# Kernel optimization log

Measured on AMD Instinct MI355X. Metric: run time of the kernel, lower is better.

## Reference

```python
"""Two-layer hybrid streaming-encoder trunk (chunk-causal, CHUNK = 64 frames).

Layer 0 (even): pre-RMSNorm -> one combined input projection split between
  A: multi-scale retention (RetNet, chunkwise-recurrent form, rotary q/k, per-head
     exponential decay, per-head RMS group norm, swish output gate)
  B: chunked spatial gating unit (gMLP): u * (W_s v + b) over windows of 128 frames,
     W_s block-lower-triangular at 64-frame chunk granularity, 4 channel groups
  -> concat -> one output projection -> residual; pre-RMSNorm -> SwiGLU FFN -> residual.
Layer 1 (odd): pre-RMSNorm -> one combined input projection split between
  C: HGRN2 gated linear recurrence with state expansion (chunkwise form), per-layer
     learned lower bound on the forget gate, RMS group norm + swish output gate
  D: DSA sparse attention: lightning indexer selects k = min(256, L/4) admissible keys,
     selected keys of a shared MLA-style latent are gathered; QK-norm; T5 relative bias
  -> concat -> one output projection -> residual; pre-RMSNorm -> SwiGLU FFN -> residual.

Input  x: (BATCH, SEQ, D_MODEL) float32.  Output: (BATCH, SEQ, D_MODEL).
"""
import math
import jax
import jax.numpy as jnp
from jax import lax
import numpy as np

D_MODEL = 2048
BATCH = 2
SEQ = 4096
DEPTH = 2

CHUNK = 64
EPS = 1e-6
MIX_WIDTH = D_MODEL
GROUP_WIDTH = MIX_WIDTH // 2

RET_HEADS = 4
RET_DK = GROUP_WIDTH // RET_HEADS
RET_DV = GROUP_WIDTH // RET_HEADS
ROPE_BASE = 10000.0
SGU_WINDOW = 128
SGU_GROUPS = 4
SGU_DG = GROUP_WIDTH // SGU_GROUPS
HG_HEADS = 8
HG_DK = GROUP_WIDTH // HG_HEADS
HG_DV = GROUP_WIDTH // HG_HEADS
DSA_HEADS = 8
DSA_DV = GROUP_WIDTH // DSA_HEADS
DSA_Q_RANK = 384
DSA_KV_RANK = 256
IDX_HEADS = 16
IDX_DIM = 64
TOPK_MAX = 256
Q_BLOCK = 128
REL_BUCKETS = 32
REL_MAX_DIST = 256
D_FF = ((-(-8 * D_MODEL // 3)) + 255) // 256 * 256

EVEN_IN = 4 * GROUP_WIDTH + 2 * GROUP_WIDTH
ODD_IN = 4 * GROUP_WIDTH + DSA_Q_RANK + DSA_KV_RANK + IDX_DIM + IDX_HEADS


F32 = jnp.float32


def rms_norm(x, g=None):
    xf = x.astype(F32)
    y = xf * lax.rsqrt(jnp.mean(xf * xf, axis=-1, keepdims=True) + EPS)
    if g is not None:
        y = y * g.astype(F32)
    return y.astype(x.dtype)


def layer_norm(x, g, b):
    xf = x.astype(F32)
    mu = jnp.mean(xf, axis=-1, keepdims=True)
    var = jnp.mean(jnp.square(xf - mu), axis=-1, keepdims=True)
    return ((xf - mu) * lax.rsqrt(var + EPS) * g.astype(F32) + b.astype(F32)).astype(x.dtype)


def rotary(x, pos):
    d = x.shape[-1]
    inv = ROPE_BASE ** (-jnp.arange(0, d, 2, dtype=F32) / d)
    ang = pos.astype(F32)[:, None] * inv[None, :]
    cos = jnp.cos(ang)[None, :, None, :]
    sin = jnp.sin(ang)[None, :, None, :]
    xf = x.astype(F32)
    x1, x2 = xf[..., : d // 2], xf[..., d // 2:]
    return jnp.concatenate([x1 * cos - x2 * sin, x1 * sin + x2 * cos], axis=-1)


def to_chunks(t, nc):
    b, s, h, d = t.shape
    return t.astype(F32).reshape(b, nc, CHUNK, h, d).transpose(1, 0, 3, 2, 4)


def from_chunks(t):
    nc, b, h, c, d = t.shape
    return t.transpose(1, 0, 3, 2, 4).reshape(b, nc * c, h, d)


def retention(q, k, v):
    """Chunkwise multi-scale retention. q,k: [B,S,H,dk] (rotated), v: [B,S,H,dv].
    Decay gamma^(n-m) across chunks, gamma^|n-m| inside a chunk (chunk-causal)."""
    b, s, h, dk = q.shape
    nc = s // CHUNK
    log_gamma = jnp.log(1.0 - 2.0 ** (-5.0 - jnp.arange(h, dtype=F32)))
    qc = to_chunks(q, nc)
    kc = to_chunks(k * (dk ** -0.5), nc)
    vc = to_chunks(v, nc)
    pos = jnp.arange(CHUNK, dtype=F32)
    d_intra = jnp.exp(log_gamma[:, None, None] * jnp.abs(pos[:, None] - pos[None, :]))
    scores = jnp.einsum('nbhid,nbhjd->nbhij', qc, kc) * d_intra[None, None]
    intra = jnp.einsum('nbhij,nbhje->nbhie', scores, vc)
    xi = jnp.exp(log_gamma[:, None] * (pos + 1.0))[None, :, :, None]
    zeta = jnp.exp(log_gamma[:, None] * (CHUNK - 1.0 - pos))[None, :, :, None]
    g_chunk = jnp.exp(log_gamma * CHUNK)[None, :, None, None]

    def step(state, inp):
        qi, ki, vi = inp
        cross = jnp.einsum('bhid,bhde->bhie', qi, state) * xi
        state = state * g_chunk + jnp.einsum('bhjd,bhje->bhde', ki * zeta, vi)
        return state, cross

    s0 = jnp.zeros((b, h, dk, v.shape[-1]), F32)
    _, cross = lax.scan(step, s0, (qc, kc, vc))
    return from_chunks(intra + cross)


def spatial_gating(u, v, ln_g, ln_b, w_s, b_s):
    """gMLP spatial gating over windows of SGU_WINDOW frames, SGU_GROUPS channel groups.
    u, v: [B,S,GROUP_WIDTH]; w_s: [G,W,W]; b_s: [G,W]."""
    b, s, _ = v.shape
    v = layer_norm(v, ln_g, ln_b).astype(F32)
    ch = jnp.arange(SGU_WINDOW) // CHUNK
    mask = ch[None, :] <= ch[:, None]
    w = jnp.where(mask[None], w_s.astype(F32), 0.0)
    vw = v.reshape(b, s // SGU_WINDOW, SGU_WINDOW, SGU_GROUPS, SGU_DG)
    mixed = jnp.einsum('gij,bnjgc->bnigc', w, vw) + b_s.astype(F32).T[None, None, :, :, None]
    return u.astype(F32) * mixed.reshape(b, s, GROUP_WIDTH)


def hgrn2(q, f_logits, i, lower_bound):
    """Chunkwise HGRN2. q,f_logits: [B,S,H,dk], i: [B,S,H,dv], lower_bound: [H*dk].
    S_t = diag(f_t) S_{t-1} + (1-f_t) i_t^T,  o_t = S_t^T q_t  (per-frame causal)."""
    b, s, h, dk = q.shape
    nc = s // CHUNK
    lb = lower_bound.astype(F32).reshape(h, dk)
    f = lb + (1.0 - lb) * jax.nn.sigmoid(f_logits.astype(F32))
    log_f = jnp.log(f)
    k = 1.0 - f
    qa = jax.nn.silu(q.astype(F32))
    qc, kc, lfc, vc = to_chunks(qa, nc), to_chunks(k, nc), to_chunks(log_f, nc), to_chunks(i, nc)
    causal = jnp.tril(jnp.ones((CHUNK, CHUNK), dtype=bool))

    def step(state, inp):
        qi, ki, lfi, vi = inp
        bcum = jnp.cumsum(lfi, axis=2)
        diff = bcum[:, :, :, None, :] - bcum[:, :, None, :, :]
        decay = jnp.exp(jnp.where(causal[:, :, None], diff, -jnp.inf))
        attn = jnp.einsum('bhtd,bhsd,bhtsd->bhts', qi, ki, decay)
        intra = jnp.einsum('bhts,bhse->bhte', attn, vi)
        cross = jnp.einsum('bhtd,bhde->bhte', qi * jnp.exp(bcum), state)
        blast = bcum[:, :, -1, :]
        state = state * jnp.exp(blast)[..., None] + jnp.einsum(
            'bhsd,bhse->bhde', ki * jnp.exp(blast[:, :, None, :] - bcum), vi)
        return state, intra + cross

    s0 = jnp.zeros((b, h, dk, i.shape[-1]), F32)
    _, out = lax.scan(step, s0, (qc, kc, lfc, vc))
    return from_chunks(out)


def rel_bucket(rel):
    """T5 bidirectional bucket of rel = key_pos - query_pos (int32)."""
    nb = REL_BUCKETS // 2
    max_exact = nb // 2
    ret = jnp.where(rel > 0, nb, 0)
    n = jnp.abs(rel)
    nf = jnp.maximum(n, 1).astype(F32)
    large = max_exact + (jnp.log(nf / max_exact) / math.log(REL_MAX_DIST / max_exact)
                         * (nb - max_exact)).astype(jnp.int32)
    large = jnp.minimum(large, nb - 1)
    return ret + jnp.where(n < max_exact, n, large)


def dsa_attention(c_q, c_kv, k_idx, w_idx, cq_g, ckv_g, w_uq, qn_g, w_qidx, w_uv, rel_bias):
    """DSA: lightning-indexer top-k key selection + gathered attention over a shared latent.
    c_q: [B,S,Rq], c_kv: [B,S,Rkv], k_idx: [B,S,IDX_DIM], w_idx: [B,S,IDX_HEADS]."""
    b, s, _ = c_q.shape
    n_blk = s // Q_BLOCK
    k_sel = min(TOPK_MAX, s // 4)
    cq = rms_norm(c_q, cq_g).astype(F32)
    q = (cq @ w_uq.astype(F32)).reshape(b, s, DSA_HEADS, DSA_KV_RANK)
    q = rms_norm(q, qn_g)
    kv = rms_norm(c_kv, ckv_g).astype(F32)
    q_idx = (cq @ w_qidx.astype(F32)).reshape(b, s, IDX_HEADS, IDX_DIM)
    kix = k_idx.astype(F32)
    w_h = w_idx.astype(F32) * (IDX_HEADS ** -0.5)
    key_chunk = jnp.arange(s, dtype=jnp.int32) // CHUNK

    def blocks(t):
        return t.reshape((b, n_blk, Q_BLOCK) + t.shape[2:]).swapaxes(0, 1)

    def one_block(inp):
        qb, qib, wb, blk = inp
        t = blk * Q_BLOCK + jnp.arange(Q_BLOCK, dtype=jnp.int32)
        sc = jnp.einsum('bqhd,bsd->bqhs', qib, kix) * (IDX_DIM ** -0.5)
        sc = jnp.einsum('bqh,bqhs->bqs', wb, jax.nn.relu(sc))
        admissible = key_chunk[None, :] <= (t // CHUNK)[:, None]
        sc = jnp.where(admissible[None], sc, -jnp.inf)
        _, idx = lax.top_k(sc, k_sel)
        valid = (idx // CHUNK) <= (t // CHUNK)[None, :, None]
        kv_sel = jnp.take_along_axis(kv, idx.reshape(b, -1)[..., None], axis=1)
        kv_sel = kv_sel.reshape(b, Q_BLOCK, k_sel, DSA_KV_RANK)
        logits = jnp.einsum('bqhr,bqkr->bqhk', qb.astype(F32), kv_sel) * (DSA_KV_RANK ** -0.5)
        bias = rel_bias.astype(F32)[rel_bucket(idx - t[None, :, None])]
        logits = logits + bias.transpose(0, 1, 3, 2)
        logits = jnp.where(valid[:, :, None, :], logits, -jnp.inf)
        p = jax.nn.softmax(logits, axis=-1)
        return jnp.einsum('bqhk,bqkr->bqhr', p, kv_sel)

    o = lax.map(one_block, (blocks(q), blocks(q_idx), blocks(w_h), jnp.arange(n_blk, dtype=jnp.int32)))
    o = o.swapaxes(0, 1).reshape(b, s, DSA_HEADS, DSA_KV_RANK)
    return jnp.einsum('bshr,hrd->bshd', o, w_uv.astype(F32)).reshape(b, s, GROUP_WIDTH)


def even_mixer(h, pos, w_in, w_out, sgu_ln_g, sgu_ln_b, sgu_w_s, sgu_b_s):
    b, s, _ = h.shape
    z = h @ w_in
    q, k, v, g, u, vs = jnp.split(z, 6, axis=-1)
    q = rotary(q.reshape(b, s, RET_HEADS, RET_DK), pos)
    k = rotary(k.reshape(b, s, RET_HEADS, RET_DK), pos)
    ret = retention(q, k, v.reshape(b, s, RET_HEADS, RET_DV))
    ret = rms_norm(ret).reshape(b, s, GROUP_WIDTH) * jax.nn.silu(g.astype(F32))
    sgu = spatial_gating(jax.nn.gelu(u, approximate=False), jax.nn.gelu(vs, approximate=False),
                         sgu_ln_g, sgu_ln_b, sgu_w_s, sgu_b_s)
    mixed = jnp.concatenate([ret.astype(h.dtype), sgu.astype(h.dtype)], axis=-1)
    return mixed @ w_out


def odd_mixer(h, lb, w_in, w_out, hgrn_norm_g, cq_g, ckv_g, w_uq, qn_g, w_qidx, w_uv, rel_bias):
    b, s, _ = h.shape
    z = h @ w_in
    offs = [int(o) for o in np.cumsum([GROUP_WIDTH] * 4 + [DSA_Q_RANK, DSA_KV_RANK, IDX_DIM])]
    hq, hf, hi, hg, c_q, c_kv, k_idx, w_idx = jnp.split(z, offs, axis=-1)
    hg_out = hgrn2(hq.reshape(b, s, HG_HEADS, HG_DK), hf.reshape(b, s, HG_HEADS, HG_DK),
                   hi.reshape(b, s, HG_HEADS, HG_DV), lb)
    hg_out = rms_norm(hg_out, hgrn_norm_g.reshape(HG_HEADS, HG_DV)).reshape(b, s, GROUP_WIDTH)
    hg_out = hg_out * jax.nn.silu(hg.astype(F32))
    attn = dsa_attention(c_q, c_kv, k_idx, w_idx, cq_g, ckv_g, w_uq, qn_g, w_qidx, w_uv, rel_bias)
    mixed = jnp.concatenate([hg_out.astype(h.dtype), attn.astype(h.dtype)], axis=-1)
    return mixed @ w_out


def swiglu(h, wg, wu, wd):
    return (jax.nn.silu(h @ wg) * (h @ wu)) @ wd


def setup_inputs(seed: int = 0) -> dict:
    key = jax.random.key(seed)
    ks = iter(jax.random.split(key, 32))
    n_even = (DEPTH + 1) // 2
    n_odd = DEPTH // 2

    def nrm(shape, scale):
        return jax.random.normal(next(ks), shape, F32) * scale

    def gain(shape):
        return 1.0 + 0.01 * jax.random.normal(next(ks), shape, F32)

    return {
        "x": nrm((BATCH, SEQ, D_MODEL), 1.0),
        "ln_mix_g": gain((DEPTH, D_MODEL)),
        "ln_ffn_g": gain((DEPTH, D_MODEL)),
        "w_ffn_gate": nrm((DEPTH, D_MODEL, D_FF), D_MODEL ** -0.5),
        "w_ffn_up": nrm((DEPTH, D_MODEL, D_FF), D_MODEL ** -0.5),
        "w_ffn_down": nrm((DEPTH, D_FF, D_MODEL), D_FF ** -0.5),
        "rel_bias": nrm((REL_BUCKETS, DSA_HEADS), 0.2),
        "ev_w_in": nrm((n_even, D_MODEL, EVEN_IN), D_MODEL ** -0.5),
        "ev_w_out": nrm((n_even, MIX_WIDTH, D_MODEL), MIX_WIDTH ** -0.5),
        "sgu_ln_g": gain((n_even, GROUP_WIDTH)),
        "sgu_ln_b": nrm((n_even, GROUP_WIDTH), 0.01),
        "sgu_w_s": nrm((n_even, SGU_GROUPS, SGU_WINDOW, SGU_WINDOW), SGU_WINDOW ** -0.5),
        "sgu_b_s": gain((n_even, SGU_GROUPS, SGU_WINDOW)),
        "od_w_in": nrm((n_odd, D_MODEL, ODD_IN), D_MODEL ** -0.5),
        "od_w_out": nrm((n_odd, MIX_WIDTH, D_MODEL), MIX_WIDTH ** -0.5),
        "hgrn_lb": nrm((DEPTH, GROUP_WIDTH), 0.1),
        "hgrn_norm_g": gain((n_odd, GROUP_WIDTH)),
        "dsa_cq_g": gain((n_odd, DSA_Q_RANK)),
        "dsa_ckv_g": gain((n_odd, DSA_KV_RANK)),
        "dsa_w_uq": nrm((n_odd, DSA_Q_RANK, DSA_HEADS * DSA_KV_RANK), DSA_Q_RANK ** -0.5),
        "dsa_qnorm_g": gain((n_odd, DSA_KV_RANK)),
        "dsa_w_qidx": nrm((n_odd, DSA_Q_RANK, IDX_HEADS * IDX_DIM), DSA_Q_RANK ** -0.5),
        "dsa_w_uv": nrm((n_odd, DSA_HEADS, DSA_KV_RANK, DSA_DV), DSA_KV_RANK ** -0.5),
    }


def reference(x, ln_mix_g, ln_ffn_g, w_ffn_gate, w_ffn_up, w_ffn_down, rel_bias,
              ev_w_in, ev_w_out, sgu_ln_g, sgu_ln_b, sgu_w_s, sgu_b_s,
              od_w_in, od_w_out, hgrn_lb, hgrn_norm_g, dsa_cq_g, dsa_ckv_g,
              dsa_w_uq, dsa_qnorm_g, dsa_w_qidx, dsa_w_uv):
    s = x.shape[1]
    pos = jnp.arange(s, dtype=jnp.int32)
    lb_soft = jax.nn.softmax(hgrn_lb.astype(F32), axis=0)
    lb_layers = jnp.cumsum(lb_soft, axis=0) - lb_soft[0]
    for layer in range(DEPTH):
        h = rms_norm(x, ln_mix_g[layer])
        j = layer // 2
        if layer % 2 == 0:
            mix = even_mixer(h, pos, ev_w_in[j], ev_w_out[j], sgu_ln_g[j], sgu_ln_b[j],
                             sgu_w_s[j], sgu_b_s[j])
        else:
            mix = odd_mixer(h, lb_layers[layer], od_w_in[j], od_w_out[j], hgrn_norm_g[j],
                            dsa_cq_g[j], dsa_ckv_g[j], dsa_w_uq[j], dsa_qnorm_g[j],
                            dsa_w_qidx[j], dsa_w_uv[j], rel_bias)
        x = x + mix.astype(x.dtype)
        h = rms_norm(x, ln_ffn_g[layer])
        x = x + swiglu(h, w_ffn_gate[layer], w_ffn_up[layer], w_ffn_down[layer]).astype(x.dtype)
    return x
```

## Files before the change

### kernel.hip

```cpp
#include <hip/hip_runtime.h>
#include <hip/hip_cooperative_groups.h>
#include <cstdio>
#include <cstdint>
namespace cg = cooperative_groups;

#define LAS __attribute__((address_space(3)))
typedef unsigned short bf16;
typedef short bf16x8 __attribute__((ext_vector_type(8)));
typedef float f32x2 __attribute__((ext_vector_type(2)));
typedef float f32x4 __attribute__((ext_vector_type(4)));
typedef float f32x16 __attribute__((ext_vector_type(16)));
typedef unsigned u32x2 __attribute__((ext_vector_type(2)));
typedef unsigned u32x4 __attribute__((ext_vector_type(4)));

constexpr int BATCH = 2, SEQ = 4096, DM = 2048, M = BATCH * SEQ, FF = 5632;
constexpr int EVEN_IN = 6144, ODD_IN = 4816, ODD_PAD = 4864;
constexpr float EPS = 1e-6f;
constexpr int Z1_HQ = 0, Z1_HF = 1024, Z1_HI = 2048, Z1_HGATE = 3072, Z1_CQ = 4096, Z1_CKV = 4480, Z1_KIDX = 4736, Z1_WIDX = 4800;

__device__ __forceinline__ unsigned f2bf(float f) { unsigned u = __float_as_uint(f); return (u + 0x7fffu + ((u >> 16) & 1u)) >> 16; }
typedef __bf16 bf16x2_t __attribute__((ext_vector_type(2)));
__device__ __forceinline__ unsigned pk2(float lo, float hi) { const f32x2 v = {lo, hi}; const bf16x2_t b = __builtin_convertvector(v, bf16x2_t); return __builtin_bit_cast(unsigned, b); }
__device__ __forceinline__ bf16 f2bf1(float f) { return (bf16)(pk2(f, 0.f) & 0xffffu); }
__device__ __forceinline__ float bflo(unsigned w) { return __uint_as_float(w << 16); }
__device__ __forceinline__ float bfhi(unsigned w) { return __uint_as_float(w & 0xffff0000u); }
__device__ __forceinline__ float bf2f(bf16 b) { return __uint_as_float(((unsigned)b) << 16); }
template <int CTRL> __device__ __forceinline__ float dpp_f(float x) { return __builtin_bit_cast(float, __builtin_amdgcn_update_dpp(0, __builtin_bit_cast(int, x), CTRL, 0xF, 0xF, true)); }
__device__ __forceinline__ float row_sum8(float x) { x += dpp_f<0xB1>(x); x += dpp_f<0x4E>(x); x += dpp_f<0x141>(x); return x; }
__device__ __forceinline__ float row_sum16(float x) { x = row_sum8(x); x += dpp_f<0x140>(x); return x; }
__device__ __forceinline__ float row_max16(float x) { x = fmaxf(x, dpp_f<0xB1>(x)); x = fmaxf(x, dpp_f<0x4E>(x)); x = fmaxf(x, dpp_f<0x141>(x)); x = fmaxf(x, dpp_f<0x140>(x)); return x; }
__device__ __forceinline__ float rdlane(float x, int l) { return __builtin_bit_cast(float, __builtin_amdgcn_readlane(__builtin_bit_cast(int, x), l)); }
__device__ __forceinline__ float wave_sum(float v) { v = row_sum16(v); return (rdlane(v, 0) + rdlane(v, 16)) + (rdlane(v, 32) + rdlane(v, 48)); }
__device__ __forceinline__ float wave_max(float v) { v = row_max16(v); return fmaxf(fmaxf(rdlane(v, 0), rdlane(v, 16)), fmaxf(rdlane(v, 32), rdlane(v, 48))); }
__device__ __forceinline__ float sigmoidf_(float x) { return 1.0f / (1.0f + __expf(-x)); }
__device__ __forceinline__ float siluf_(float x) { return x / (1.0f + __expf(-x)); }
#define LDS_WAIT() asm volatile("s_waitcnt lgkmcnt(0)" ::: "memory")
#define LDS_BAR() do { asm volatile("s_waitcnt lgkmcnt(0)" ::: "memory"); __builtin_amdgcn_s_barrier(); asm volatile("" ::: "memory"); } while (0)

#ifndef PG8_WGM
#define PG8_WGM 2
#endif
namespace pg8 {
constexpr int BM = 256, BK = 64, HALF = 128, HTB = HALF * BK * 2  , STAGE_BYTES = 8 * HTB, NXCD = 8, WGM = PG8_WGM;

__host__ __device__ __forceinline__ int lds_byte(int r, int c) { const int st = (r >> 4) * 2 + (c >> 5), rr = r & 15, cc = c & 31, ob = rr * 64 + cc * 2; return st * 1024 + (ob ^ (((ob >> 9) & 1) << 5)); }
__host__ __device__ __forceinline__ void stage_rc(int b, int& R, int& C) { const int st = b / 1024, sb = b % 1024, swz = sb ^ (((sb >> 9) & 1) << 5); R = (st >> 1) * 16 + swz / 64; C = (st & 1) * 32 + (swz % 64) / 2; }
__host__ __device__ __forceinline__ int perm32(int rho) { const int n = rho >> 4, i = rho & 15; return 8 * (i >> 2) + 4 * n + (i & 3); }

struct Unit { int pm, pn, half; };
struct Gemm { const bf16* A; const bf16* Bt; int M, N, K, lda, ldb; };

struct StaticOrder {
    int nM, nN, nwg, G, c, wgm;
    __host__ __device__ void init(int M_, int N_, int G_, int c_, int wgm_ = WGM) { nM = M_ / BM; nN = N_ / BM; nwg = nM * nN; G = G_; c = c_; wgm = wgm_; }
    __host__ __device__ bool next(int i, Unit& u) const {
        if (c < 0) return false;
        const int base = i * G, rem = nwg - base; if (rem <= 0) return false;
        long L; u.half = -1;
        if (rem >= G || 2 * rem > G) { L = (long)base + c; if (L >= nwg) return false; }
        else { if (c >= 2 * rem) return false; L = (long)base + (c >> 1); u.half = c & 1; }
        int wgid = (int)L;
#ifndef PG8_NO_XCD_REMAP
        { const int q = nwg / NXCD, r = nwg % NXCD, xcd = wgid % NXCD, off = wgid / NXCD; wgid = (xcd < r ? xcd * (q + 1) : r * (q + 1) + (xcd - r) * q) + off; }
#endif
        const int nig = wgm * nN, gid = wgid / nig, fm = gid * wgm, gsz = (nM - fm) < wgm ? (nM - fm) : wgm;
        u.pm = fm + ((wgid % nig) % gsz); u.pn = (wgid % nig) / gsz; return true;
    }
};

__device__ __forceinline__ unsigned cvt_pk_bf16(float lo, float hi) { return pk2(lo, hi); }
__device__ __forceinline__ f32x2 gelu_pk(f32x2 v) {
    const f32x2 av = __builtin_elementwise_abs(v), d = av * 0.2316418882f + 1.0f;
    f32x2 t; t.x = __builtin_amdgcn_rcpf(d.x); t.y = __builtin_amdgcn_rcpf(d.y);
    f32x2 q = t * 0.5307027145f + (-0.7265760135f); q = q * t + 0.7107068705f; q = q * t + (-0.142248368f); q = q * t + 0.127414796f; q = q * t;
    const f32x2 s = (v * v) * (-0.72134752044f);
    f32x2 e; e.x = __builtin_amdgcn_exp2f(s.x); e.y = __builtin_amdgcn_exp2f(s.y);
    const f32x2 m = v * (q * e), r = v - m;
    f32x2 o; o.x = v.x < 0.f ? m.x : r.x; o.y = v.y < 0.f ? m.y : r.y; return o;
}

struct EpiBf16 {
    static constexpr bool PERM = true;
    bf16* O0; int ld0; bf16* O1; int ld1; int split_pn; int gelu_pn; const float* ssq;
    __device__ __forceinline__ void operator()(const f32x4 (&acc)[2][2][4][2], const Unit& u, int wr, int wc, int fr, int fq) const {
        const int row0 = u.pm * BM + wr * 64 + fr;
        bf16* base = O0; int ldc = ld0; int colt = u.pn * BM;
        if (u.pn >= split_pn) { base = O1; ldc = ld1; colt = (u.pn - split_pn) * BM; }
        const bool act = u.pn >= gelu_pn;
        const int col0 = colt + wc * 32 + 8 * fq;
#pragma unroll
        for (int ai = 0; ai < 2; ++ai) { if (u.half >= 0 && u.half != ai) continue;
#pragma unroll
            for (int m = 0; m < 4; ++m) { const int row = row0 + ai * HALF + m * 16; bf16* rowp = base + (size_t)row * ldc + col0;
                const float rs = ssq ? __builtin_amdgcn_rsqf(ssq[row] * (1.0f / 2048.0f) + 1e-6f) : 1.0f;
#pragma unroll
                for (int bj = 0; bj < 2; ++bj) { f32x4 v0 = acc[ai][bj][m][0] * rs, v1 = acc[ai][bj][m][1] * rs;
                    if (act) { f32x2 a = gelu_pk((f32x2){v0[0], v0[1]}), b = gelu_pk((f32x2){v0[2], v0[3]}), c = gelu_pk((f32x2){v1[0], v1[1]}), d = gelu_pk((f32x2){v1[2], v1[3]});
                        v0 = (f32x4){a.x, a.y, b.x, b.y}; v1 = (f32x4){c.x, c.y, d.x, d.y}; }
                    u32x4 w; w.x = cvt_pk_bf16(v0[0], v0[1]); w.y = cvt_pk_bf16(v0[2], v0[3]); w.z = cvt_pk_bf16(v1[0], v1[1]); w.w = cvt_pk_bf16(v1[2], v1[3]);
                    *(u32x4*)(rowp + bj * HALF) = w; } } }
    }
};
struct EpiRes {
    static constexpr bool PERM = true;
    const float* base; float* out; int ldc; bf16* xb; float* ssq;
    __device__ __forceinline__ void operator()(const f32x4 (&acc)[2][2][4][2], const Unit& u, int wr, int wc, int fr, int fq) const {
        const int row0 = u.pm * BM + wr * 64 + fr, col0 = u.pn * BM + wc * 32 + 8 * fq;
#pragma unroll
        for (int ai = 0; ai < 2; ++ai) { if (u.half >= 0 && u.half != ai) continue;
#pragma unroll
            for (int m = 0; m < 4; ++m) { const int row = row0 + ai * HALF + m * 16; const size_t off = (size_t)row * ldc + col0; float sq = 0.f;
#pragma unroll
                for (int bj = 0; bj < 2; ++bj) { const f32x4 b0 = *(const f32x4*)(base + off + bj * HALF), b1 = *(const f32x4*)(base + off + bj * HALF + 4);
                    const f32x4 v0 = b0 + acc[ai][bj][m][0], v1 = b1 + acc[ai][bj][m][1];
                    *(f32x4*)(out + off + bj * HALF) = v0; *(f32x4*)(out + off + bj * HALF + 4) = v1;
                    if (xb) { u32x4 w; w.x = cvt_pk_bf16(v0[0], v0[1]); w.y = cvt_pk_bf16(v0[2], v0[3]); w.z = cvt_pk_bf16(v1[0], v1[1]); w.w = cvt_pk_bf16(v1[2], v1[3]); *(u32x4*)(xb + off + bj * HALF) = w;
                        sq += ((v0[0] * v0[0] + v0[1] * v0[1]) + (v0[2] * v0[2] + v0[3] * v0[3])) + ((v1[0] * v1[0] + v1[1] * v1[1]) + (v1[2] * v1[2] + v1[3] * v1[3])); } }
                if (xb) { sq += __shfl_xor(sq, 16); sq += __shfl_xor(sq, 32); if (fq == 0) atomicAdd(ssq + row, sq); }
                asm volatile("" ::: "memory"); } }
    }
};
struct EpiSwiglu {
    static constexpr bool PERM = true;
    bf16* O; int ldc; const float* ssq;
    __device__ __forceinline__ void operator()(const f32x4 (&acc)[2][2][4][2], const Unit& u, int wr, int wc, int fr, int fq) const {
        const int row0 = u.pm * BM + wr * 64 + fr, col0 = u.pn * HALF + wc * 32 + 8 * fq;
#pragma unroll
        for (int ai = 0; ai < 2; ++ai) { if (u.half >= 0 && u.half != ai) continue;
#pragma unroll
            for (int m = 0; m < 4; ++m) { const int row = row0 + ai * HALF + m * 16; bf16* rowp = O + (size_t)row * ldc + col0;
                const float rs = __builtin_amdgcn_rsqf(ssq[row] * (1.0f / 2048.0f) + 1e-6f);
                float r[8];
#pragma unroll
                for (int n = 0; n < 2; ++n)
#pragma unroll
                    for (int j = 0; j < 4; ++j) { const float g = acc[ai][0][m][n][j] * rs, up = acc[ai][1][m][n][j] * rs; r[4 * n + j] = g * __builtin_amdgcn_rcpf(1.0f + __expf(-g)) * up; }
                u32x4 w; w.x = cvt_pk_bf16(r[0], r[1]); w.y = cvt_pk_bf16(r[2], r[3]); w.z = cvt_pk_bf16(r[4], r[5]); w.w = cvt_pk_bf16(r[6], r[7]);
                *(u32x4*)rowp = w; } }
    }
};

template <class Epi, bool ALIGN_EPI, bool SP2>
__device__ __forceinline__ void gemm_phase(LAS unsigned char* lds, const Gemm g, const StaticOrder& S, const Epi& E) {
    const int tid = threadIdx.x, wid = __builtin_amdgcn_readfirstlane(tid >> 6), lane = tid & 63, wr = wid >> 2, wc = wid & 3, fr = lane & 15, fq = lane >> 4;
    const int K = g.K, nt = K / BK;
    unsigned voffA[2], voffB[2];
#pragma unroll
    for (int i = 0; i < 2; ++i) { int R, C; stage_rc(tid * 16 + i * 8192, R, C); const int Rb = Epi::PERM ? ((R & ~31) + perm32(R & 31)) : R;
        voffA[i] = (unsigned)(R * g.lda + C) * 2u; voffB[i] = (unsigned)(Rb * g.ldb + C) * 2u; }
    const size_t kstep = (size_t)(BK * 2);
    const size_t hstepA = (size_t)HALF * g.lda * 2, hstepB = (size_t)HALF * g.ldb * 2;
    const size_t tstepA = 2 * hstepA, tstepB = 2 * hstepB;
    const unsigned ldsw = (unsigned)wid * 1024u;
    const int aoff = lds_byte(wr * 64 + fr, fq * 8), boff = lds_byte(wc * 32 + fr, fq * 8);
#define PG8_SA(b, h) (((b) * 2 + (h)) * HTB)
#define PG8_SB(b, h) ((4 + (b) * 2 + (h)) * HTB)
#define PG8_STAGE(bufoff, gbase, voff) do { _Pragma("unroll") for (int _i = 0; _i < 2; ++_i) \
        __builtin_amdgcn_global_load_lds((const unsigned*)((const char*)(gbase) + (voff)[_i]), (LAS unsigned*)(lds + (bufoff) + ldsw + _i * 8192), 16, 0, 0); } while (0)
#define PG8_LDA(dst, b, h) do { _Pragma("unroll") for (int m = 0; m < 4; ++m) _Pragma("unroll") for (int k = 0; k < 2; ++k) dst[m][k] = *(const LAS bf16x8*)(lds + PG8_SA(b, h) + aoff + m * 2048 + k * 1024); } while (0)
#define PG8_LDB(dst, b, h) do { _Pragma("unroll") for (int n = 0; n < 2; ++n) _Pragma("unroll") for (int k = 0; k < 2; ++k) dst[n][k] = *(const LAS bf16x8*)(lds + PG8_SB(b, h) + boff + n * 2048 + k * 1024); } while (0)
#define PG8_MMA(ai, bj, At, Bt) do { __builtin_amdgcn_s_setprio(1); _Pragma("unroll") for (int m = 0; m < 4; ++m) _Pragma("unroll") for (int n = 0; n < 2; ++n) _Pragma("unroll") for (int k = 0; k < 2; ++k) \
        acc[ai][bj][m][n] = __builtin_amdgcn_mfma_f32_16x16x32_bf16(Bt[n][k], At[m][k], acc[ai][bj][m][n], 0, 0, 0); __builtin_amdgcn_s_setprio(0); } while (0)
#define PG8_WAIT_V(n) asm volatile("s_waitcnt vmcnt(" #n ")" ::: "memory")
#define PG8_WAIT_L(n) asm volatile("s_waitcnt lgkmcnt(" #n ")" ::: "memory")
#define PG8_BAR __builtin_amdgcn_s_barrier()
#define PG8_SCHED __builtin_amdgcn_sched_barrier(0)
    Unit cur, nxt; int ui = 0;
    if (!S.next(0, cur)) return;
    f32x4 acc[2][2][4][2];
#pragma unroll
    for (int a = 0; a < 2; ++a)
#pragma unroll
        for (int b = 0; b < 2; ++b)
#pragma unroll
            for (int m = 0; m < 4; ++m)
#pragma unroll
                for (int n = 0; n < 2; ++n) acc[a][b][m][n] = (f32x4){0.f, 0.f, 0.f, 0.f};
    bf16x8 At[4][2], B0[2][2], B1[2][2];
    const char* cA = (const char*)g.A + (size_t)cur.pm * tstepA; const char* cB = (const char*)g.Bt + (size_t)cur.pn * tstepB;
    if constexpr (SP2) {
        PG8_STAGE(PG8_SB(0, 0), cB, voffB); PG8_STAGE(PG8_SB(0, 1), cB + hstepB, voffB); PG8_STAGE(PG8_SA(0, 0), cA, voffA); PG8_STAGE(PG8_SA(0, 1), cA + hstepA, voffA);
        if (wr == 1) PG8_BAR;
        PG8_WAIT_V(2); PG8_BAR;
        PG8_STAGE(PG8_SB(1, 0), cB + kstep, voffB); PG8_STAGE(PG8_SA(1, 0), cA + kstep, voffA); PG8_STAGE(PG8_SB(1, 1), cB + hstepB + kstep, voffB);
        PG8_WAIT_V(6); PG8_BAR;
    } else {
        PG8_STAGE(PG8_SB(0, 0), cB, voffB); PG8_STAGE(PG8_SA(0, 0), cA, voffA); PG8_STAGE(PG8_SB(0, 1), cB + hstepB, voffB); PG8_STAGE(PG8_SA(0, 1), cA + hstepA, voffA);
        if (wr == 1) PG8_BAR;
        PG8_WAIT_V(4); PG8_BAR;
        PG8_STAGE(PG8_SB(1, 0), cB + kstep, voffB); PG8_STAGE(PG8_SA(1, 0), cA + kstep, voffA); PG8_STAGE(PG8_SB(1, 1), cB + hstepB + kstep, voffB);
        PG8_WAIT_V(6); PG8_BAR;
    }
    for (;;) {
        const bool has_next = S.next(ui + 1, nxt);
        const char* nA = has_next ? (const char*)g.A + (size_t)nxt.pm * tstepA : cA; const char* nB = has_next ? (const char*)g.Bt + (size_t)nxt.pn * tstepB : cB;
        const int uh = cur.half;
#define PG8_MMF0(At, B0, B1) do { PG8_MMA(0, 0, At, B0); PG8_MMA(0, 1, At, B1); } while (0)
#define PG8_MMF1(At, B0, B1) do { PG8_MMA(1, 0, At, B0); PG8_MMA(1, 1, At, B1); } while (0)
#define PG8_MMN(At, B0, B1) do { } while (0)
#define PG8_KLOOP(MM0, MM1) \
        for (int t = 0; t < nt; t += 2) { \
            const bool last = (t == nt - 2); \
            const char* a1 = cA + (size_t)(t + 1) * kstep; \
            const char* a2 = last ? nA : cA + (size_t)(t + 2) * kstep; const char* b2 = last ? nB : cB + (size_t)(t + 2) * kstep; \
            const char* a3 = a2 + kstep; const char* b3 = b2 + kstep; \
            if constexpr (SP2) { \
            PG8_LDB(B0, 0, 0); PG8_LDB(B1, 0, 1); PG8_SCHED; PG8_LDA(At, 0, 0); PG8_STAGE(PG8_SA(1, 1), a1 + hstepA, voffA); \
            PG8_WAIT_V(8); PG8_WAIT_L(0); PG8_BAR; MM0(At, B0, B1); PG8_BAR; PG8_SCHED; \
            PG8_LDA(At, 0, 1); PG8_STAGE(PG8_SB(0, 0), b2, voffB); PG8_STAGE(PG8_SB(0, 1), b2 + hstepB, voffB); PG8_STAGE(PG8_SA(0, 0), a2, voffA); \
            PG8_WAIT_V(8); PG8_WAIT_L(0); PG8_BAR; MM1(At, B0, B1); PG8_BAR; PG8_SCHED; \
            PG8_LDB(B0, 1, 0); PG8_LDB(B1, 1, 1); PG8_SCHED; PG8_LDA(At, 1, 0); PG8_STAGE(PG8_SA(0, 1), a2 + hstepA, voffA); \
            PG8_WAIT_V(8); PG8_WAIT_L(0); PG8_BAR; MM0(At, B0, B1); PG8_BAR; PG8_SCHED; \
            PG8_LDA(At, 1, 1); PG8_STAGE(PG8_SB(1, 0), b3, voffB); PG8_STAGE(PG8_SB(1, 1), b3 + hstepB, voffB); PG8_STAGE(PG8_SA(1, 0), a3, voffA); \
            PG8_WAIT_V(8); PG8_WAIT_L(0); PG8_BAR; MM1(At, B0, B1); PG8_BAR; PG8_SCHED; \
            } else { \
            PG8_LDB(B0, 0, 0); PG8_SCHED; PG8_LDA(At, 0, 0); PG8_STAGE(PG8_SA(1, 1), a1 + hstepA, voffA); \
            PG8_WAIT_L(8); PG8_BAR; PG8_WAIT_L(0); PG8_MMA(0, 0, At, B0); PG8_BAR; PG8_SCHED; \
            PG8_LDB(B1, 0, 1); PG8_STAGE(PG8_SB(0, 0), b2, voffB); \
            PG8_BAR; PG8_WAIT_L(0); PG8_MMA(0, 1, At, B1); PG8_BAR; \
            PG8_LDA(At, 0, 1); PG8_STAGE(PG8_SA(0, 0), a2, voffA); \
            PG8_BAR; PG8_WAIT_L(0); PG8_MMA(1, 0, At, B0); PG8_BAR; PG8_SCHED; \
            PG8_STAGE(PG8_SB(0, 1), b2 + hstepB, voffB); \
            PG8_WAIT_V(6); PG8_BAR; PG8_MMA(1, 1, At, B1); PG8_BAR; \
            PG8_LDB(B0, 1, 0); PG8_SCHED; PG8_LDA(At, 1, 0); PG8_STAGE(PG8_SA(0, 1), a2 + hstepA, voffA); \
            PG8_WAIT_L(8); PG8_BAR; PG8_WAIT_L(0); PG8_MMA(0, 0, At, B0); PG8_BAR; PG8_SCHED; \
            PG8_LDB(B1, 1, 1); PG8_STAGE(PG8_SB(1, 0), b3, voffB); \
            PG8_BAR; PG8_WAIT_L(0); PG8_MMA(0, 1, At, B1); PG8_BAR; \
            PG8_LDA(At, 1, 1); PG8_STAGE(PG8_SA(1, 0), a3, voffA); \
            PG8_BAR; PG8_WAIT_L(0); PG8_MMA(1, 0, At, B0); PG8_BAR; PG8_SCHED; \
            PG8_STAGE(PG8_SB(1, 1), b3 + hstepB, voffB); \
            PG8_WAIT_V(6); PG8_BAR; PG8_MMA(1, 1, At, B1); PG8_BAR; \
            } \
        }
        if (uh < 0) { PG8_KLOOP(PG8_MMF0, PG8_MMF1) } else if (uh == 0) { PG8_KLOOP(PG8_MMF0, PG8_MMN) } else { PG8_KLOOP(PG8_MMN, PG8_MMF1) }
#undef PG8_KLOOP
#undef PG8_MMF0
#undef PG8_MMF1
#undef PG8_MMN
        if constexpr (ALIGN_EPI) { if (wr == 0) PG8_BAR; }
        E(acc, cur, wr, wc, fr, fq);
        if (!has_next) break;
#pragma unroll
        for (int a = 0; a < 2; ++a)
#pragma unroll
            for (int b = 0; b < 2; ++b)
#pragma unroll
                for (int m = 0; m < 4; ++m)
#pragma unroll
                    for (int n = 0; n < 2; ++n) acc[a][b][m][n] = (f32x4){0.f, 0.f, 0.f, 0.f};
        cur = nxt; cA = nA; cB = nB; ++ui;
        if constexpr (ALIGN_EPI) { if (wr == 1) PG8_BAR; }
    }
    PG8_WAIT_V(0);
    if constexpr (!ALIGN_EPI) { if (wr == 0) PG8_BAR; }
    PG8_BAR;
#undef PG8_SA
#undef PG8_SB
#undef PG8_STAGE
#undef PG8_LDA
#undef PG8_LDB
#undef PG8_MMA
#undef PG8_WAIT_V
#undef PG8_WAIT_L
#undef PG8_BAR
#undef PG8_SCHED
}
}

constexpr size_t SZ_WIN0 = (size_t)EVEN_IN * DM * 2, SZ_WOUT0 = (size_t)DM * DM * 2, SZ_WGU = (size_t)2 * FF * DM * 2, SZ_WD = (size_t)DM * FF * 2;
constexpr size_t SZ_WIN1 = (size_t)ODD_PAD * DM * 2, SZ_WOUT1 = (size_t)DM * DM * 2, SZ_WDSA = (size_t)3072 * 384 * 2, SZ_WUVT = (size_t)8 * 128 * 256 * 2;
constexpr size_t WS_CTL = 0, CTL_BYTES = 1u << 20, WS_BAR = WS_CTL + 896 * 1024, BAR_BYTES = 16384, WS_SSQ = WS_CTL + 512 * 1024, WS_QCNT = WS_CTL + 640 * 1024;
constexpr size_t WS_WIN1 = WS_CTL + CTL_BYTES, WS_WOUT1 = WS_WIN1 + SZ_WIN1, WS_WGU1 = WS_WOUT1 + SZ_WOUT1, WS_WD1 = WS_WGU1 + SZ_WGU, WS_WDSA = WS_WD1 + SZ_WD;
constexpr size_t WS_WUVT = WS_WDSA + SZ_WDSA;
constexpr size_t WS_B = WS_WUVT + SZ_WUVT;
constexpr size_t WS_WIN0 = WS_B, WS_WOUT0 = WS_WIN0 + SZ_WIN0, WS_WGU0 = WS_WOUT0 + SZ_WOUT0, WS_WD0 = WS_WGU0 + SZ_WGU, WS_B_END = WS_WD0 + SZ_WD;
constexpr size_t WS_MIX1 = WS_B, WS_QRAW = WS_MIX1 + (size_t)M * 2048 * 2, WS_QI = WS_QRAW + (size_t)M * 2048 * 2;
static_assert(WS_QI + (size_t)M * 1024 * 2 <= WS_B_END, "layer-1 overlay fits in the layer-0 weight region");
constexpr size_t WS_XN = WS_B_END;
constexpr size_t WS_Z = WS_XN + (size_t)M * DM * 2;
constexpr size_t WS_X1 = WS_Z + (size_t)M * EVEN_IN * 2;
constexpr size_t WS_RAW = WS_X1 + (size_t)M * DM * 4;
constexpr size_t WS_MIX0 = WS_RAW + (size_t)M * 1024 * 2;
constexpr size_t WS_KVN = WS_MIX0, WS_SEL = WS_KVN + (size_t)M * 256 * 2, WS_NSEL = WS_SEL + (size_t)M * 256 * 2, WS_MSCQ = WS_NSEL + (size_t)M * 4;
constexpr size_t WS_ROPE = WS_MIX0 + (size_t)M * DM * 2;
constexpr size_t WS_END = WS_ROPE + (size_t)2 * SEQ * 128 * 4;
static_assert(WS_MSCQ + (size_t)M * 4 <= WS_ROPE, "layer-1 small buffers fit in MIX0");
static_assert(WS_END <= 473360896ull, "workspace map exceeds the guaranteed d_ws size");

constexpr int LDS_BYTES = 163840;
constexpr int NPHASES = 17;

struct Args {
    const float* in[23];
    float* out; unsigned char* ws;
    int ph_lo, ph_hi, flags, pad;
};
enum { I_X = 0, I_LN_MIX, I_LN_FFN, I_WG, I_WU, I_WD, I_RELB, I_EV_WIN, I_EV_WOUT, I_SGU_LNG, I_SGU_LNB, I_SGU_WS, I_SGU_BS, I_OD_WIN, I_OD_WOUT, I_HG_LB, I_HG_NG,
       I_CQ_G, I_CKV_G, I_W_UQ, I_QN_G, I_W_QIDX, I_W_UV };

__device__ __forceinline__ f32x4 mma_tile(const LAS bf16* A, int lda, const LAS bf16* B, int ldb, int ksteps, f32x4 acc, int r, int g) {
    const LAS bf16* pa = A + r * lda + g * 8; const LAS bf16* pb = B + r * ldb + g * 8;
    for (int s = 0; s < ksteps; ++s) {
        const bf16x8 a = *(const LAS bf16x8*)(pa + s * 32); const bf16x8 b = *(const LAS bf16x8*)(pb + s * 32);
        acc = __builtin_amdgcn_mfma_f32_16x16x32_bf16(a, b, acc, 0, 0, 0);
    }
    return acc;
}


#define XB_TMO      128
#define XB_XCNT(j)  (256  + 64 * (j))
#define XB_XSUB(j)  (1280 + 64 * (j))
#define XB_XGEN(j)  (2304 + 64 * (j))
#define XB_TOP      3328
#define XB_TOPGEN   3392
#define XCD_BAR_WORDS 3456
#define XB_SPIN_CAP (1u << 20)
__device__ __forceinline__ unsigned xb_ld(unsigned* p)              { return __hip_atomic_load(p, __ATOMIC_RELAXED, __HIP_MEMORY_SCOPE_AGENT); }
__device__ __forceinline__ unsigned xb_add(unsigned* p, unsigned v) { return __hip_atomic_fetch_add(p, v, __ATOMIC_RELAXED, __HIP_MEMORY_SCOPE_AGENT); }
__device__ __forceinline__ unsigned xb_xcc_id() { return (unsigned)__builtin_amdgcn_s_getreg((3 << 11) | 20) & 0xFu; }
#define XB_SPIN(cond, bar) do { unsigned _sp = 0; while (cond) { __builtin_amdgcn_s_sleep(1); \
    if ((++_sp & 255u) == 0u) { if (xb_ld(&(bar)[XB_TMO])) break; if (_sp > XB_SPIN_CAP) { atomicAdd(&(bar)[XB_TMO], 1u); break; } } } } while (0)
struct XcdBarrier { unsigned* bar; unsigned x; volatile LAS unsigned* st; };
__device__ __forceinline__ XcdBarrier xcd_barrier_post(unsigned* bar, volatile LAS unsigned* st) {
    XcdBarrier b; b.bar = bar; b.x = xb_xcc_id(); b.st = st;
    if (threadIdx.x == 0) (void)xb_add(&bar[XB_XCNT(b.x)], 1u);
    return b;
}
__device__ __forceinline__ void xcd_barrier_complete(unsigned* bar, unsigned x, unsigned& nloc, unsigned& nx) {
    const unsigned G = gridDim.x * gridDim.y * gridDim.z;
    unsigned sum, cnt, mine, sp = 0u;
    for (;;) {
        sum = 0u; cnt = 0u; mine = 0u;
#pragma unroll
        for (unsigned j = 0; j < 16; ++j) { const unsigned c = xb_ld(&bar[XB_XCNT(j)]); sum += c; cnt += (c > 0u) ? 1u : 0u; mine = (j == x) ? c : mine; }
        if (sum == G) break;
        __builtin_amdgcn_s_sleep(1);
        if ((++sp & 255u) == 0u) { if (xb_ld(&bar[XB_TMO])) break; if (sp > XB_SPIN_CAP) { atomicAdd(&bar[XB_TMO], 1u); break; } }
    }
    nloc = mine > 0u ? mine : 1u; nx = cnt > 0u ? cnt : 1u;
}
__device__ __forceinline__ void xcd_barrier(const XcdBarrier& b) {
    asm volatile("s_waitcnt vmcnt(0)" ::: "memory");
    __syncthreads();
    if (threadIdx.x == 0) {
        unsigned* bar = b.bar;
        __builtin_amdgcn_s_waitcnt(0);
        unsigned nloc = b.st[0], nx = b.st[1];
        if (nloc == 0u) { xcd_barrier_complete(bar, b.x, nloc, nx); b.st[0] = nloc; b.st[1] = nx; }
        const unsigned old = xb_add(&bar[XB_XSUB(b.x)], 1u);
        const unsigned gen = old / nloc;
        if (old + 1u == (gen + 1u) * nloc) {
            __builtin_amdgcn_fence(__ATOMIC_RELEASE, "agent");
            asm volatile("s_waitcnt vmcnt(0)" ::: "memory");
            const unsigned og = xb_add(&bar[XB_TOP], 1u);
            const unsigned tg = og / nx;
            if (og + 1u == (tg + 1u) * nx) xb_add(&bar[XB_TOPGEN], 1u);
            else XB_SPIN(xb_ld(&bar[XB_TOPGEN]) == tg, bar);
            __builtin_amdgcn_fence(__ATOMIC_ACQUIRE, "agent");
            xb_add(&bar[XB_XGEN(b.x)], 1u);
            asm volatile("s_waitcnt vmcnt(0)" ::: "memory");
        } else {
            XB_SPIN(xb_ld(&bar[XB_XGEN(b.x)]) == gen, bar);
            __builtin_amdgcn_fence(__ATOMIC_ACQUIRE, "agent");
            asm volatile("s_waitcnt vmcnt(0)" ::: "memory");
        }
    }
    __syncthreads();
}

struct TrD { const float* W; const float* ks; bf16* WT; int N, ldd, row_off, mode, k0, n0; };
__device__ __forceinline__ void tr_set(TrD& d, const float* W, int N, bf16* WT, int ldd, int row_off, int mode, const float* ks, int item) {
    const int nblk = (N + 63) >> 6, kb = item / nblk, nb = item - kb * nblk;
    d.W = W; d.ks = ks; d.WT = WT; d.N = N; d.ldd = ldd; d.row_off = row_off; d.mode = mode; d.k0 = 64 * kb; d.n0 = 64 * nb;
}
__device__ __forceinline__ void tr_load(const TrD& d, f32x4 (&R)[16], int lane) {
    const int n = d.n0 + 4 * (lane & 15); const bool ok = n < d.N;
    const float* p = d.W + (size_t)(d.k0 + (lane >> 4)) * d.N + n;
#pragma unroll
    for (int i = 0; i < 16; ++i) R[i] = ok ? *(const f32x4*)(p + (size_t)(4 * i) * d.N) : (f32x4){0.f, 0.f, 0.f, 0.f};
}
__device__ __forceinline__ void tr_finish(const TrD& d, const f32x4 (&R)[16], LAS float* scr, int lane) {
#pragma unroll
    for (int i = 0; i < 16; ++i) { const int kk = 4 * i + (lane >> 4); *(LAS f32x4*)(scr + kk * 68 + 4 * (kk >> 3) + 4 * (lane & 15)) = R[i]; }
    LDS_WAIT(); asm volatile("" ::: "memory");
    const int c = lane & 7; const LAS float* s = scr + (8 * c) * 68 + 4 * c;
    f32x4 g0 = (f32x4){1.f, 1.f, 1.f, 1.f}, g1 = g0;
    if (d.ks) { g0 = *(const f32x4*)(d.ks + d.k0 + 8 * c); g1 = *(const f32x4*)(d.ks + d.k0 + 8 * c + 4); }
#pragma unroll
    for (int j = 0; j < 8; ++j) { const int nl = (lane >> 3) + 8 * j, n = d.n0 + nl;
        u32x4 o; o.x = pk2(s[0 * 68 + nl] * g0.x, s[1 * 68 + nl] * g0.y); o.y = pk2(s[2 * 68 + nl] * g0.z, s[3 * 68 + nl] * g0.w);
        o.z = pk2(s[4 * 68 + nl] * g1.x, s[5 * 68 + nl] * g1.y); o.w = pk2(s[6 * 68 + nl] * g1.z, s[7 * 68 + nl] * g1.w);
        const int mr = (d.mode == 0) ? n : (256 * (n >> 7) + (n & 127) + (d.mode == 2 ? 128 : 0));
        if (n < d.N) *(u32x4*)(d.WT + (size_t)(d.row_off + mr) * d.ldd + d.k0 + 8 * c) = o; }
    LDS_WAIT(); asm volatile("" ::: "memory");
}
__device__ __forceinline__ void rms_row_to_bf16(const float* xrow, const float* gain, bf16* orow, int lane) {
    const f32x4* xr = (const f32x4*)xrow + lane; const f32x4* gr = (const f32x4*)gain + lane;
    f32x4 v[8]; float s = 0.f;
#pragma unroll
    for (int j = 0; j < 8; ++j) { v[j] = xr[64 * j]; s += (v[j].x * v[j].x + v[j].y * v[j].y) + (v[j].z * v[j].z + v[j].w * v[j].w); }
    const float rstd = __builtin_amdgcn_rsqf(wave_sum(s) * (1.0f / DM) + EPS);
    u32x2* o8 = (u32x2*)orow + lane;
#pragma unroll
    for (int j = 0; j < 8; ++j) { const f32x4 gg = gr[64 * j]; u32x2 w; w.x = pk2(v[j].x * rstd * gg.x, v[j].y * rstd * gg.y); w.y = pk2(v[j].z * rstd * gg.z, v[j].w * rstd * gg.w); o8[64 * j] = w; }
}
__device__ __forceinline__ void norm_rows(const float* X, const float* gain, bf16* XN, int gw, int NGW, int lane) {
    asm volatile("" : "+v"(lane));
    for (int m = gw; m < M; m += NGW) rms_row_to_bf16(X + (size_t)m * DM, gain, XN + (size_t)m * DM, lane);
}


template <int SET>
__device__ __forceinline__ bool conv_desc(const Args& a, int r, TrD& d) {
    unsigned char* ws = a.ws;
    constexpr int J_IN0 = (DM / 64) * (EVEN_IN / 64), J_SQ = (DM / 64) * (DM / 64), J_GU = (DM / 64) * (FF / 64), J_DN = (FF / 64) * (DM / 64), J_IN1 = (DM / 64) * ((ODD_IN + 63) / 64),
                  J_UQ = (384 / 64) * (2048 / 64), J_QI = (384 / 64) * (1024 / 64), J_UV = 8 * (256 / 64) * (128 / 64);
    const float* wg = a.in[I_WG]; const float* wu = a.in[I_WU]; const float* wd = a.in[I_WD];
    if (r < 0) return false;
    if (SET == 0) { if (r >= J_IN0) return false; tr_set(d, a.in[I_EV_WIN], EVEN_IN, (bf16*)(ws + WS_WIN0), DM, 0, 0, nullptr, r); return true; }
    if (SET == 1) {
        if (r < J_SQ) { tr_set(d, a.in[I_EV_WOUT], DM, (bf16*)(ws + WS_WOUT0), DM, 0, 0, nullptr, r); return true; } r -= J_SQ;
        if (r < J_GU) { tr_set(d, wg, FF, (bf16*)(ws + WS_WGU0), DM, 0, 1, a.in[I_LN_FFN], r); return true; } r -= J_GU;
        if (r < J_GU) { tr_set(d, wu, FF, (bf16*)(ws + WS_WGU0), DM, 0, 2, a.in[I_LN_FFN], r); return true; } r -= J_GU;
        if (r < J_DN) { tr_set(d, wd, DM, (bf16*)(ws + WS_WD0), FF, 0, 0, nullptr, r); return true; } r -= J_DN;
        if (r < J_IN1) { tr_set(d, a.in[I_OD_WIN], ODD_IN, (bf16*)(ws + WS_WIN1), DM, 0, 0, a.in[I_LN_MIX] + DM, r); return true; } r -= J_IN1;
        if (r < J_UQ) { tr_set(d, a.in[I_W_UQ], 2048, (bf16*)(ws + WS_WDSA), 384, 0, 0, a.in[I_CQ_G], r); return true; } r -= J_UQ;
        if (r < J_QI) { tr_set(d, a.in[I_W_QIDX], 1024, (bf16*)(ws + WS_WDSA), 384, 2048, 0, a.in[I_CQ_G], r); return true; }
        return false; }
    if (SET == 3) {
        if (r < J_GU) { tr_set(d, wg + (size_t)DM * FF, FF, (bf16*)(ws + WS_WGU1), DM, 0, 1, a.in[I_LN_FFN] + DM, r); return true; } r -= J_GU;
        if (r < J_GU) { tr_set(d, wu + (size_t)DM * FF, FF, (bf16*)(ws + WS_WGU1), DM, 0, 2, a.in[I_LN_FFN] + DM, r); return true; }
        return false; }
    if (r < J_DN) { tr_set(d, wd + (size_t)FF * DM, DM, (bf16*)(ws + WS_WD1), FF, 0, 0, nullptr, r); return true; } r -= J_DN;
    if (r < J_SQ) { tr_set(d, a.in[I_OD_WOUT], DM, (bf16*)(ws + WS_WOUT1), DM, 0, 0, nullptr, r); return true; } r -= J_SQ;
    if (r < J_UV) { const int h = r >> 3; tr_set(d, a.in[I_W_UV] + (size_t)h * 256 * 128, 128, (bf16*)(ws + WS_WUVT), 256, 128 * h, 0, nullptr, r & 7); return true; }
    return false;
}
template <int SET>
__device__ __forceinline__ void conv_set(const Args& a, LAS unsigned char* lds, int tid, int lane, int wave, int gwv, int ngw, int gth, int nth) {
    LAS float* scr = (LAS float*)(lds + wave * 17920);
    asm volatile("" : "+v"(lane));
    TrD d0, d1; f32x4 R0[16], R1[16];
    int it = gwv; bool v0 = conv_desc<SET>(a, it, d0);
    if (v0) tr_load(d0, R0, lane);
    while (v0) {
        const bool v1 = conv_desc<SET>(a, it + ngw, d1);
        if (v1) tr_load(d1, R1, lane);
        tr_finish(d0, R0, scr, lane);
        if (!v1) break;
        it += 2 * ngw; v0 = conv_desc<SET>(a, it, d0);
        if (v0) tr_load(d0, R0, lane);
        tr_finish(d1, R1, scr, lane);
    }
    if (SET == 1) {
        const size_t n16 = (size_t)(ODD_PAD - ODD_IN) * DM * 2 / 16; u32x4* p = (u32x4*)((bf16*)(a.ws + WS_WIN1) + (size_t)ODD_IN * DM);
        for (size_t i = gth; i < n16; i += nth) p[i] = (u32x4){0u, 0u, 0u, 0u}; }
}
__device__ __forceinline__ void p0_prologue(const Args& a, LAS unsigned char* lds, int tid, int lane, int wave, int G) {
    unsigned char* ws = a.ws;
    const int gw = blockIdx.x * 8 + wave, NGW = G * 8;
    conv_set<0>(a, lds, tid, lane, wave, gw, NGW, blockIdx.x * 512 + tid, G * 512);
    for (int i = blockIdx.x * 512 + tid; i < 3 * M; i += G * 512) ((float*)(ws + WS_SSQ))[i] = 0.f;
    if (blockIdx.x == 0 && tid < 64) ((unsigned*)(ws + WS_QCNT))[tid] = 0u;
    { float* ct = (float*)(ws + WS_ROPE); float* st = ct + (size_t)SEQ * 128;
      for (int u = blockIdx.x * 512 + tid; u < SEQ * 128; u += G * 512) { const int t = u >> 7, i = u & 127;
          const float inv = powf(10000.0f, -(float)(2 * i) / 256.0f); const float ang = (float)t * inv; float s, c; sincosf(ang, &s, &c); ct[u] = c; st[u] = s; } }
    norm_rows(a.in[I_X], a.in[I_LN_MIX], (bf16*)(ws + WS_XN), gw, NGW, lane);
}

constexpr size_t WS_QE = WS_X1, WS_KST = WS_QE + (size_t)16 * 1024 * 1024, WS_VTT = WS_KST + (size_t)16 * 1024 * 1024, WS_INTRA = WS_VTT + (size_t)16 * 1024 * 1024, WS_DEC = WS_CTL;
constexpr size_t WS_OBUF = WS_X1;
static_assert(WS_INTRA + (size_t)M * 1024 * 2 <= WS_X1 + (size_t)M * DM * 4 && (size_t)1024 * 128 * 4 <= CTL_BYTES, "scan scratch fits in X1 / CTL");

template <int DK, bool HG>
__device__ __forceinline__ void prep_item(const Args& a, LAS unsigned char* lds, int item, int tid, int lane, int wave) {
    constexpr int DV = DK, LQ = DK + 8, LT = 72, KS = DK / 32, NH = HG ? 8 : 4;
    constexpr int O_QE = 0, O_KE = O_QE + 64 * LQ * 2, O_KST = O_KE + 64 * LQ * 2, O_VT = O_KST + DK * LT * 2, O_P = O_VT + DV * LT * 2, O_TAB = O_P + 64 * LT * 2;
    static_assert(O_TAB + 4096 <= LDS_BYTES, "prep LDS map");
    LAS bf16* Qe = (LAS bf16*)(lds + O_QE); LAS bf16* Ke = (LAS bf16*)(lds + O_KE); LAS bf16* KsT = (LAS bf16*)(lds + O_KST); LAS bf16* VT = (LAS bf16*)(lds + O_VT);
    LAS bf16* Pm = (LAS bf16*)(lds + O_P); LAS float* TAB = (LAS float*)(lds + O_TAB);
    const int r = lane & 15, g = lane >> 4;
    const int c = item & 63, bh = item >> 6, b = bh / NH, h = bh % NH;
    const bf16* Z = (const bf16*)(a.ws + WS_Z);
    const int ldz = HG ? ODD_PAD : EVEN_IN, cq = HG ? (Z1_HQ + h * 128) : (h * 256), ck = HG ? (Z1_HF + h * 128) : (1024 + h * 256), cv = HG ? (Z1_HI + h * 128) : (2048 + h * 256);
    const size_t t0 = (size_t)b * SEQ + (size_t)c * 64;
    bf16* RAW = (bf16*)(a.ws + WS_INTRA);
    if (!HG) { const float lgam = log2f(1.0f - exp2f(-5.0f - (float)h)); if (tid < 65) TAB[tid] = exp2f(lgam * (float)tid); }
#pragma unroll
    for (int k = 0; k < DV / 64; ++k) { const int eg = wave + 8 * k, i = lane; const u32x4 rv = *(const u32x4*)(Z + (t0 + i) * ldz + cv + 8 * eg);
#pragma unroll
        for (int e = 0; e < 4; ++e) { VT[(8 * eg + 2 * e) * LT + i] = (bf16)(rv[e] & 0xffffu); VT[(8 * eg + 2 * e + 1) * LT + i] = (bf16)(rv[e] >> 16); } }
    if (!HG) {
        __syncthreads();
#pragma unroll
        for (int k = 0; k < 2; ++k) { const int d0 = 8 * (wave + 8 * k), i = lane; const bf16* zr = Z + (t0 + i) * ldz;
            const u32x4 rq1 = *(const u32x4*)(zr + cq + d0), rq2 = *(const u32x4*)(zr + cq + 128 + d0), rk1 = *(const u32x4*)(zr + ck + d0), rk2 = *(const u32x4*)(zr + ck + 128 + d0);
            const float* cp = (const float*)(a.ws + WS_ROPE) + (size_t)(c * 64 + i) * 128 + d0; const float* sp = cp + (size_t)SEQ * 128;
            const f32x4 c0 = *(const f32x4*)cp, c1 = *(const f32x4*)(cp + 4), s0 = *(const f32x4*)sp, s1 = *(const f32x4*)(sp + 4);
            const float zeta = TAB[63 - i];
            float q1[8], q2[8], k1[8], k2[8], cs[8], sn[8];
#pragma unroll
            for (int e = 0; e < 4; ++e) { q1[2 * e] = bflo(rq1[e]); q1[2 * e + 1] = bfhi(rq1[e]); q2[2 * e] = bflo(rq2[e]); q2[2 * e + 1] = bfhi(rq2[e]);
                k1[2 * e] = bflo(rk1[e]); k1[2 * e + 1] = bfhi(rk1[e]); k2[2 * e] = bflo(rk2[e]); k2[2 * e + 1] = bfhi(rk2[e]);
                cs[e] = c0[e]; cs[4 + e] = c1[e]; sn[e] = s0[e]; sn[4 + e] = s1[e]; }
            float qa[8], qb[8], ka[8], kb[8];
#pragma unroll
            for (int e = 0; e < 8; ++e) { qa[e] = q1[e] * cs[e] - q2[e] * sn[e]; qb[e] = q1[e] * sn[e] + q2[e] * cs[e];
                ka[e] = (k1[e] * cs[e] - k2[e] * sn[e]) * 0.0625f; kb[e] = (k1[e] * sn[e] + k2[e] * cs[e]) * 0.0625f; }
            u32x4 w;
            w.x = pk2(qa[0], qa[1]); w.y = pk2(qa[2], qa[3]); w.z = pk2(qa[4], qa[5]); w.w = pk2(qa[6], qa[7]); *(LAS u32x4*)(Qe + i * LQ + d0) = w;
            w.x = pk2(qb[0], qb[1]); w.y = pk2(qb[2], qb[3]); w.z = pk2(qb[4], qb[5]); w.w = pk2(qb[6], qb[7]); *(LAS u32x4*)(Qe + i * LQ + 128 + d0) = w;
            w.x = pk2(ka[0], ka[1]); w.y = pk2(ka[2], ka[3]); w.z = pk2(ka[4], ka[5]); w.w = pk2(ka[6], ka[7]); *(LAS u32x4*)(Ke + i * LQ + d0) = w;
            w.x = pk2(kb[0], kb[1]); w.y = pk2(kb[2], kb[3]); w.z = pk2(kb[4], kb[5]); w.w = pk2(kb[6], kb[7]); *(LAS u32x4*)(Ke + i * LQ + 128 + d0) = w;
#pragma unroll
            for (int e = 0; e < 8; ++e) { KsT[(d0 + e) * LT + i] = f2bf1(ka[e] * zeta); KsT[(128 + d0 + e) * LT + i] = f2bf1(kb[e] * zeta); }
        }
    } else {
        const int d = tid & 127, seg = tid >> 7;
        const float l0 = a.in[I_HG_LB][h * 128 + d], l1 = a.in[I_HG_LB][1024 + h * 128 + d]; const float lb = __builtin_amdgcn_rcpf(1.0f + __expf(l0 - l1));
        unsigned rfq[16];
#pragma unroll
        for (int tt = 0; tt < 16; ++tt) { const bf16* zr = Z + (t0 + 16 * seg + tt) * ldz; rfq[tt] = (unsigned)zr[ck + d] | ((unsigned)zr[cq + d] << 16); }
        float cs[16], om[16]; float run = 0.f;
#pragma unroll
        for (int tt = 0; tt < 16; ++tt) { const float fl = bflo(rfq[tt]); const float sg = __builtin_amdgcn_rcpf(1.0f + __expf(-fl)); const float f = lb + (1.0f - lb) * sg;
            om[tt] = (1.0f - lb) * (1.0f - sg); run += __logf(f); cs[tt] = run; }
        TAB[256 + seg * 128 + d] = run;
        __syncthreads();
        float off = 0.f, tot = 0.f;
#pragma unroll
        for (int s2 = 0; s2 < 4; ++s2) { const float v = TAB[256 + s2 * 128 + d]; tot += v; if (s2 < seg) off += v; }
        if (seg == 0) TAB[d] = __expf(tot);
        float ks[16];
#pragma unroll
        for (int tt = 0; tt < 16; ++tt) { const float bc = fmaxf(off + cs[tt], -80.0f); const float qv = bfhi(rfq[tt]); const float qs = qv * __builtin_amdgcn_rcpf(1.0f + __expf(-qv));
            const int t = 16 * seg + tt;
            Qe[t * LQ + d] = f2bf1(qs * __expf(bc)); Ke[t * LQ + d] = f2bf1(om[tt] * __expf(-bc)); ks[tt] = om[tt] * __expf(fmaxf(tot, -80.0f) - bc); }
        u32x4 w;
        w.x = pk2(ks[0], ks[1]); w.y = pk2(ks[2], ks[3]); w.z = pk2(ks[4], ks[5]); w.w = pk2(ks[6], ks[7]); *(LAS u32x4*)(KsT + d * LT + 16 * seg) = w;
        w.x = pk2(ks[8], ks[9]); w.y = pk2(ks[10], ks[11]); w.z = pk2(ks[12], ks[13]); w.w = pk2(ks[14], ks[15]); *(LAS u32x4*)(KsT + d * LT + 16 * seg + 8) = w;
    }
    __syncthreads();
#pragma unroll
    for (int tt = 0; tt < 2; ++tt) { const int t = 2 * wave + tt, ti = t >> 2, tj = t & 3;
        f32x4 s = mma_tile(Ke + 16 * tj * LQ, LQ, Qe + 16 * ti * LQ, LQ, KS, (f32x4){0.f, 0.f, 0.f, 0.f}, r, g);
        const int i = 16 * ti + r;
#pragma unroll
        for (int jj = 0; jj < 4; ++jj) { const int j = 16 * tj + 4 * g + jj;
            if (!HG) { const int dd = i > j ? i - j : j - i; s[jj] *= TAB[dd]; } else { if (j > i) s[jj] = 0.f; } }
        u32x2 w; w.x = pk2(s[0], s[1]); w.y = pk2(s[2], s[3]); *(LAS u32x2*)(Pm + i * LT + 16 * tj + 4 * g) = w; }
    __syncthreads();
#pragma unroll
    for (int k = 0; k < DV / 32; ++k) { const int t = wave + 8 * k, ti = t & 3, te = t >> 2;
        const f32x4 o = mma_tile(VT + 16 * te * LT, LT, Pm + 16 * ti * LT, LT, 2, (f32x4){0.f, 0.f, 0.f, 0.f}, r, g);
        u32x2 w; w.x = pk2(o[0], o[1]); w.y = pk2(o[2], o[3]);
        *(u32x2*)(RAW + (t0 + 16 * ti + r) * 1024 + h * DV + 16 * te + 4 * g) = w; }
    { bf16* QEg = (bf16*)(a.ws + WS_QE) + (size_t)item * 64 * DK; bf16* KSTg = (bf16*)(a.ws + WS_KST) + (size_t)item * DK * 64; bf16* VTTg = (bf16*)(a.ws + WS_VTT) + (size_t)item * DV * 64;
#pragma unroll
      for (int k = 0; k < DK / 64; ++k) { const int u = tid + 512 * k; const int i = u / (DK / 8), cc = u % (DK / 8);
          *(u32x4*)(QEg + (size_t)u * 8) = *(const LAS u32x4*)(Qe + i * LQ + 8 * cc);
          const int d = u >> 3, c8 = u & 7;
          *(u32x4*)(KSTg + (size_t)u * 8) = *(const LAS u32x4*)(KsT + d * LT + 8 * c8);
          *(u32x4*)(VTTg + (size_t)u * 8) = *(const LAS u32x4*)(VT + d * LT + 8 * c8); }
      if (HG && tid < 128) ((float*)(a.ws + WS_DEC))[(size_t)item * 128 + tid] = TAB[tid]; }
    __syncthreads();
}

template <int DK, bool HG>
__device__ __forceinline__ void scan_item(const Args& a, LAS unsigned char* lds, int item, int tid, int lane, int wave) {
    constexpr int DV = DK, LQ = DK + 8, LT = 72, KS = DK / 32, DT = DK / 128, NH = HG ? 8 : 4, NSL = DV / 32, NU = DK / 64;
    constexpr int O_QE = 0, O_KST = O_QE + 64 * LQ * 2, O_VT = O_KST + DK * LT * 2, O_STB = O_VT + 32 * LT * 2, O_TAB = O_STB + 32 * LQ * 2;
    LAS bf16* Qe = (LAS bf16*)(lds + O_QE); LAS bf16* KsT = (LAS bf16*)(lds + O_KST); LAS bf16* VT = (LAS bf16*)(lds + O_VT);
    LAS bf16* STb = (LAS bf16*)(lds + O_STB); LAS float* TAB = (LAS float*)(lds + O_TAB);
    const int r = lane & 15, g = lane >> 4;
    constexpr int NBH = 64 / NSL;
    const int bh = item % NBH, sl = item / NBH, b = bh / NH, h = bh % NH;
    bf16* RAW = (bf16*)(a.ws + WS_RAW);
    const bf16* QEg = (const bf16*)(a.ws + WS_QE) + (size_t)bh * 64 * 64 * DK; const bf16* KSTg = (const bf16*)(a.ws + WS_KST) + (size_t)bh * 64 * DK * 64;
    const bf16* VTTg = (const bf16*)(a.ws + WS_VTT) + (size_t)bh * 64 * DV * 64 + (size_t)sl * 32 * 64; const float* DECg = (const float*)(a.ws + WS_DEC) + (size_t)bh * 64 * 128;
    if (!HG) { const float lgam = log2f(1.0f - exp2f(-5.0f - (float)h)); if (tid < 65) TAB[tid] = exp2f(lgam * (float)tid); }
    f32x4 st[DT][2];
#pragma unroll
    for (int dt = 0; dt < DT; ++dt) { st[dt][0] = (f32x4){0.f, 0.f, 0.f, 0.f}; st[dt][1] = (f32x4){0.f, 0.f, 0.f, 0.f}; }
    const int dbase = wave * (DK / 8), ti = wave >> 1, te = wave & 1;
    const size_t tok0 = (size_t)b * SEQ;
    bf16* outp = RAW + (tok0 + 16 * ti + r) * 1024 + h * DV + sl * 32 + 16 * te + 4 * g;
    const bf16* inp = (const bf16*)(a.ws + WS_INTRA) + (tok0 + 16 * ti + r) * 1024 + h * DV + sl * 32 + 16 * te + 4 * g;
    u32x4 rqeA[NU], rksA[NU], rvtA, rqeB[NU], rksB[NU], rvtB; u32x2 rinA, rinB; f32x4 rdecA[DT], rdecB[DT];
#define SCAN_LOAD(c_, rqe, rks, rvt, rin, rdec) do { \
        _Pragma("unroll") for (int k = 0; k < NU; ++k) { const int u = tid + 512 * k; \
            rqe[k] = *(const u32x4*)(QEg + (size_t)(c_) * 64 * DK + (size_t)u * 8); rks[k] = *(const u32x4*)(KSTg + (size_t)(c_) * DK * 64 + (size_t)u * 8); } \
        if (tid < 256) rvt = *(const u32x4*)(VTTg + (size_t)(c_) * DV * 64 + (size_t)tid * 8); \
        rin = *(const u32x2*)(inp + (size_t)(c_) * 64 * 1024); \
        if (HG) { _Pragma("unroll") for (int dt = 0; dt < DT; ++dt) rdec[dt] = *(const f32x4*)(DECg + (size_t)(c_) * 128 + dbase + 16 * dt + 4 * g); } \
    } while (0)
#define SCAN_STEP(c_, rqe, rks, rvt, rin, rdec) do { \
          \
        _Pragma("unroll") for (int k = 0; k < NU; ++k) { const int u = tid + 512 * k; const int i = u / (DK / 8), cc = u % (DK / 8); \
            *(LAS u32x4*)(Qe + i * LQ + 8 * cc) = rqe[k]; *(LAS u32x4*)(KsT + (u >> 3) * LT + 8 * (u & 7)) = rks[k]; } \
        if (tid < 256) *(LAS u32x4*)(VT + (tid >> 3) * LT + 8 * (tid & 7)) = rvt; \
        _Pragma("unroll") for (int dt = 0; dt < DT; ++dt) \
            _Pragma("unroll") for (int et = 0; et < 2; ++et) { u32x2 w; w.x = pk2(st[dt][et][0], st[dt][et][1]); w.y = pk2(st[dt][et][2], st[dt][et][3]); \
                *(LAS u32x2*)(STb + (16 * et + r) * LQ + dbase + 16 * dt + 4 * g) = w; } \
        const u32x2 inx = rin; f32x4 dec[DT]; \
        _Pragma("unroll") for (int dt = 0; dt < DT; ++dt) dec[dt] = HG ? rdec[dt] : (f32x4){0.f, 0.f, 0.f, 0.f}; \
        LDS_BAR(); \
        if ((c_) + 2 < 64) SCAN_LOAD((c_) + 2, rqe, rks, rvt, rin, rdec); \
          \
        const f32x4 accc = mma_tile(STb + 16 * te * LQ, LQ, Qe + 16 * ti * LQ, LQ, KS, (f32x4){0.f, 0.f, 0.f, 0.f}, r, g); \
        { const float xi = HG ? 1.0f : TAB[16 * ti + r + 1]; \
          u32x2 w; w.x = pk2(bflo(inx.x) + xi * accc[0], bfhi(inx.x) + xi * accc[1]); w.y = pk2(bflo(inx.y) + xi * accc[2], bfhi(inx.y) + xi * accc[3]); \
          *(u32x2*)(outp + (size_t)(c_) * 64 * 1024) = w; } \
          \
        const float g64 = HG ? 1.0f : TAB[64]; \
        _Pragma("unroll") for (int dt = 0; dt < DT; ++dt) \
            _Pragma("unroll") for (int et = 0; et < 2; ++et) { const int d0 = dbase + 16 * dt; \
                const f32x4 dd = HG ? dec[dt] : (f32x4){g64, g64, g64, g64}; \
                st[dt][et] = mma_tile(KsT + d0 * LT, LT, VT + 16 * et * LT, LT, 2, st[dt][et] * dd, r, g); } \
        LDS_BAR(); \
    } while (0)
    SCAN_LOAD(0, rqeA, rksA, rvtA, rinA, rdecA);
    SCAN_LOAD(1, rqeB, rksB, rvtB, rinB, rdecB);
    __syncthreads();
    for (int c = 0; c < 64; c += 2) {
        SCAN_STEP(c, rqeA, rksA, rvtA, rinA, rdecA);
        SCAN_STEP(c + 1, rqeB, rksB, rvtB, rinB, rdecB);
    }
#undef SCAN_STEP
#undef SCAN_LOAD
    __syncthreads();
}

__device__ __forceinline__ void sgu_item(const Args& a, LAS unsigned char* lds, int item, int tid, int lane, int wave) {
    constexpr int LW = 136;
    constexpr int O_W = 0, O_V = O_W + 128 * LW * 2, O_ST = O_V + 256 * LW * 2;
    LAS bf16* Wm = (LAS bf16*)(lds + O_W); LAS bf16* VnT = (LAS bf16*)(lds + O_V); LAS float* ST = (LAS float*)(lds + O_ST);
    const int win = item >> 2, grp = item & 3, r = lane & 15, g = lane >> 4;
    const bf16* Z = (const bf16*)(a.ws + WS_Z); bf16* MIX0 = (bf16*)(a.ws + WS_MIX0);
    const size_t tok0 = (size_t)win * 128;
    { const float* ws_ = a.in[I_SGU_WS] + (size_t)grp * 128 * 128;
      for (int u = tid; u < 128 * 16; u += 512) { const int i = u >> 4, j0 = (u & 15) * 8;
          const f32x4 w0 = *(const f32x4*)(ws_ + i * 128 + j0), w1 = *(const f32x4*)(ws_ + i * 128 + j0 + 4);
          const bool ok = (j0 >> 6) <= (i >> 6);
          u32x4 o; o.x = ok ? pk2(w0.x, w0.y) : 0u; o.y = ok ? pk2(w0.z, w0.w) : 0u; o.z = ok ? pk2(w1.x, w1.y) : 0u; o.w = ok ? pk2(w1.z, w1.w) : 0u;
          *(LAS u32x4*)(Wm + i * LW + j0) = o; } }
#pragma unroll 1
    for (int half = 0; half < 4; ++half) {
        u32x4 p0[4], p1[4];
#pragma unroll
        for (int tt = 0; tt < 4; ++tt) { const int j = wave * 16 + half * 4 + tt; const bf16* zr = Z + (tok0 + j) * EVEN_IN + 5120;
            p0[tt] = *(const u32x4*)(zr + lane * 8); p1[tt] = *(const u32x4*)(zr + 512 + lane * 8); }
        __builtin_amdgcn_sched_barrier(0);
#pragma unroll
        for (int tt = 0; tt < 4; ++tt) { const int j = wave * 16 + half * 4 + tt;
            float x[16];
#pragma unroll
            for (int e = 0; e < 4; ++e) { x[2 * e] = bflo(p0[tt][e]); x[2 * e + 1] = bfhi(p0[tt][e]); x[8 + 2 * e] = bflo(p1[tt][e]); x[8 + 2 * e + 1] = bfhi(p1[tt][e]); }
            float s = 0.f;
#pragma unroll
            for (int e = 0; e < 16; ++e) s += x[e];
            const float mean = wave_sum(s) * (1.0f / 1024.0f); float q = 0.f;
#pragma unroll
            for (int e = 0; e < 16; ++e) { const float dd = x[e] - mean; q += dd * dd; }
            const float var = wave_sum(q) * (1.0f / 1024.0f);
            if (lane == 0) { ST[2 * j] = mean; ST[2 * j + 1] = __builtin_amdgcn_rsqf(var + EPS); } } }
    __syncthreads();
    { const float* lng = a.in[I_SGU_LNG] + 256 * grp; const float* lnb = a.in[I_SGU_LNB] + 256 * grp;
      u32x4 pv[8];
#pragma unroll
      for (int k = 0; k < 8; ++k) { const int u = tid + 512 * k; const int j = u & 127, c0 = (u >> 7) * 8; pv[k] = *(const u32x4*)(Z + (tok0 + j) * EVEN_IN + 5120 + 256 * grp + c0); }
      __builtin_amdgcn_sched_barrier(0);
#pragma unroll
      for (int k = 0; k < 8; ++k) { const int u = tid + 512 * k; const int j = u & 127, c0 = (u >> 7) * 8; const u32x4 p = pv[k];
          const float mean = ST[2 * j], rstd = ST[2 * j + 1];
#pragma unroll
          for (int e = 0; e < 4; ++e) { const float x0 = (bflo(p[e]) - mean) * rstd * lng[c0 + 2 * e] + lnb[c0 + 2 * e], x1 = (bfhi(p[e]) - mean) * rstd * lng[c0 + 2 * e + 1] + lnb[c0 + 2 * e + 1];
              VnT[(c0 + 2 * e) * LW + j] = f2bf1(x0); VnT[(c0 + 2 * e + 1) * LW + j] = f2bf1(x1); } } }
    u32x2 upv[2][8];
#pragma unroll
    for (int q = 0; q < 2; ++q)
#pragma unroll
        for (int it = 0; it < 8; ++it) upv[q][it] = *(const u32x2*)(Z + (tok0 + 16 * it + r) * EVEN_IN + 4096 + 256 * grp + 16 * (2 * wave + q) + 4 * g);
    __syncthreads();
    const float* bs = a.in[I_SGU_BS] + 128 * grp;
#pragma unroll
    for (int q = 0; q < 2; ++q)
#pragma unroll
        for (int it = 0; it < 8; ++it) { const int ct = 2 * wave + q;
            const f32x4 acc = mma_tile(VnT + 16 * ct * LW, LW, Wm + 16 * it * LW, LW, 4, (f32x4){0.f, 0.f, 0.f, 0.f}, r, g);
            const int i = 16 * it + r, c = 16 * ct + 4 * g; const float bias = bs[i];
            const u32x2 up = upv[q][it];
            u32x2 w; w.x = pk2(bflo(up.x) * (acc[0] + bias), bfhi(up.x) * (acc[1] + bias)); w.y = pk2(bflo(up.y) * (acc[2] + bias), bfhi(up.y) * (acc[3] + bias));
            *(u32x2*)(MIX0 + (tok0 + i) * DM + 1024 + 256 * grp + c) = w; }
    __syncthreads();
}

template <bool HG>
__device__ __forceinline__ void postnorm_rows(const Args& a, int gw, int NGW, int lane) {
    asm volatile("" : "+v"(lane));
    const bf16* RAW = (const bf16*)(a.ws + WS_RAW); const bf16* Z = (const bf16*)(a.ws + WS_Z);
    bf16* O = (bf16*)(a.ws + (HG ? WS_MIX1 : WS_MIX0)); const int ldo = DM, ldz = HG ? ODD_PAD : EVEN_IN;
    f32x4 ng[4];
    if (HG) {
#pragma unroll
        for (int e = 0; e < 4; ++e) ng[e] = *(const f32x4*)(a.in[I_HG_NG] + 16 * lane + 4 * e); }
    for (int m0 = gw; m0 < M; m0 += 2 * NGW) {
        u32x4 p0[2], p1[2], g0[2], g1[2];
#pragma unroll
        for (int q = 0; q < 2; ++q) { const int m = (m0 + q * NGW < M) ? m0 + q * NGW : m0;
            const bf16* rr = RAW + (size_t)m * 1024 + 16 * lane; const bf16* gr = Z + (size_t)m * ldz + 3072 + 16 * lane;
            p0[q] = *(const u32x4*)rr; p1[q] = *(const u32x4*)(rr + 8); g0[q] = *(const u32x4*)gr; g1[q] = *(const u32x4*)(gr + 8); }
#pragma unroll
        for (int q = 0; q < 2; ++q) { const int m = m0 + q * NGW; if (m >= M) break;
            float x[16], gt[16];
#pragma unroll
            for (int e = 0; e < 4; ++e) { x[2 * e] = bflo(p0[q][e]); x[2 * e + 1] = bfhi(p0[q][e]); x[8 + 2 * e] = bflo(p1[q][e]); x[8 + 2 * e + 1] = bfhi(p1[q][e]);
                gt[2 * e] = bflo(g0[q][e]); gt[2 * e + 1] = bfhi(g0[q][e]); gt[8 + 2 * e] = bflo(g1[q][e]); gt[8 + 2 * e + 1] = bfhi(g1[q][e]); }
            float s = 0.f;
#pragma unroll
            for (int e = 0; e < 16; ++e) s += x[e] * x[e];
            s = HG ? row_sum8(s) : row_sum16(s);
            const float rstd = __builtin_amdgcn_rsqf(s * (HG ? (1.0f / 128.0f) : (1.0f / 256.0f)) + EPS);
            float y[16];
#pragma unroll
            for (int e = 0; e < 16; ++e) { float v = x[e] * rstd; if (HG) v *= ng[e >> 2][e & 3]; y[e] = v * (gt[e] * __builtin_amdgcn_rcpf(1.0f + __expf(-gt[e]))); }
            u32x4 o0, o1; o0.x = pk2(y[0], y[1]); o0.y = pk2(y[2], y[3]); o0.z = pk2(y[4], y[5]); o0.w = pk2(y[6], y[7]); o1.x = pk2(y[8], y[9]); o1.y = pk2(y[10], y[11]); o1.z = pk2(y[12], y[13]); o1.w = pk2(y[14], y[15]);
            bf16* op = O + (size_t)m * ldo + 16 * lane; *(u32x4*)op = o0; *(u32x4*)(op + 8) = o1; }
    }
}
__device__ __forceinline__ void kvn_rows(const Args& a, int gw, int NGW, int lane) {
    asm volatile("" : "+v"(lane));
    const bf16* Z = (const bf16*)(a.ws + WS_Z); bf16* KVN = (bf16*)(a.ws + WS_KVN);
    for (int m = gw; m < M; m += NGW) {
        const u32x2 p = *(const u32x2*)(Z + (size_t)m * ODD_PAD + Z1_CKV + 4 * lane);
        const float x0 = bflo(p.x), x1 = bfhi(p.x), x2 = bflo(p.y), x3 = bfhi(p.y);
        const float rstd = __builtin_amdgcn_rsqf(wave_sum(x0 * x0 + x1 * x1 + x2 * x2 + x3 * x3) * (1.0f / 256.0f) + EPS);
        const f32x4 gg = *(const f32x4*)(a.in[I_CKV_G] + 4 * lane);
        u32x2 w; w.x = pk2(x0 * rstd * gg.x, x1 * rstd * gg.y); w.y = pk2(x2 * rstd * gg.z, x3 * rstd * gg.w);
        *(u32x2*)(KVN + (size_t)m * 256 + 4 * lane) = w;
        { const bf16* cr = Z + (size_t)m * ODD_PAD + Z1_CQ; float s = 0.f;
#pragma unroll
          for (int e = 0; e < 6; ++e) { const float x = bf2f(cr[lane + 64 * e]); s += x * x; }
          s = wave_sum(s) * (1.0f / 384.0f); if (lane == 0) ((float*)(a.ws + WS_MSCQ))[m] = s; }
    }
}

__device__ __forceinline__ unsigned f2key(float f) { const unsigned u = __float_as_uint(f); return u ^ ((u >> 31) ? 0xffffffffu : 0x80000000u); }


__device__ __forceinline__ int wave_sum_i(int v) {
    v += __builtin_amdgcn_update_dpp(0, v, 0xB1, 0xF, 0xF, true); v += __builtin_amdgcn_update_dpp(0, v, 0x4E, 0xF, 0xF, true);
    v += __builtin_amdgcn_update_dpp(0, v, 0x141, 0xF, 0xF, true); v += __builtin_amdgcn_update_dpp(0, v, 0x140, 0xF, 0xF, true);
    return (__builtin_amdgcn_readlane(v, 0) + __builtin_amdgcn_readlane(v, 16)) + (__builtin_amdgcn_readlane(v, 32) + __builtin_amdgcn_readlane(v, 48));
}
__device__ __forceinline__ void transpose32(unsigned (&A)[32]) {
    unsigned m = 0x0000FFFFu;
#pragma unroll
    for (int j = 16; j != 0; j >>= 1) {
#pragma unroll
        for (int k0 = 0; k0 < 32; ++k0) { if (k0 & j) continue; const unsigned t = (A[k0] ^ (A[k0 + j] >> j)) & m; A[k0] ^= t; A[k0 + j] ^= (t << j); }
        m ^= (m << (j >> 1));
    }
}
template <int NB>
__device__ __forceinline__ void select_top256(const LAS float* sq, int nk, unsigned short* so, int lane) {
    unsigned P[NB][32], C[NB], G[NB];
    const int nreg = nk >> 6;
#pragma unroll
    for (int b = 0; b < NB; ++b) {
#pragma unroll
        for (int k = 0; k < 32; ++k) { const int i = 32 * b + k; P[b][k] = (i < nreg) ? f2key(sq[64 * i + lane]) : 0u; }
        const int nv = nreg - 32 * b; C[b] = (nv <= 0) ? 0u : (nv >= 32 ? 0xFFFFFFFFu : (0xFFFFFFFFu << (32 - nv))); G[b] = 0u;
        transpose32(P[b]);
    }
    bool done = false;
#pragma unroll
    for (int p = 0; p < 32; ++p) {
        if (!done) {
            int c = 0; unsigned x[NB];
#pragma unroll
            for (int b = 0; b < NB; ++b) { x[b] = C[b] & P[b][p]; c += __popc(G[b] | x[b]); }
            const int cnt = wave_sum_i(c);
            if (cnt >= 256) {
#pragma unroll
                for (int b = 0; b < NB; ++b) C[b] = x[b];
                if (cnt == 256) { done = true;
#pragma unroll
                    for (int b = 0; b < NB; ++b) { G[b] |= C[b]; C[b] = 0u; } }
            } else {
#pragma unroll
                for (int b = 0; b < NB; ++b) { G[b] |= x[b]; C[b] &= ~P[b][p]; }
            }
        }
    }
    if (!done) {
        int cg = 0, cc = 0;
#pragma unroll
        for (int b = 0; b < NB; ++b) { cg += __popc(G[b]); cc += __popc(C[b]); }
        int need = 256 - wave_sum_i(cg); const int nc = wave_sum_i(cc);
        if (nc == need) {
#pragma unroll
            for (int b = 0; b < NB; ++b) G[b] |= C[b];
        } else {
            const unsigned long long lt_mask = (lane == 0) ? 0ull : (~0ull >> (64 - lane));
            for (int i = 0; i < nreg && need > 0; ++i) { const unsigned cb = (NB > 1 && i >= 32) ? C[NB - 1] : C[0]; const unsigned bit = 1u << (31 - (i & 31));
                const bool eq = (cb & bit) != 0u; const unsigned long long meq = __ballot(eq);
                if (eq && __popcll(meq & lt_mask) < need) { if (NB > 1 && i >= 32) G[NB - 1] |= bit; else G[0] |= bit; }
                need -= __popcll(meq); }
        }
    }
    int n = 0;
#pragma unroll
    for (int b = 0; b < NB; ++b) n += __popc(G[b]);
    int inc = n;
#pragma unroll
    for (int d = 1; d < 64; d <<= 1) { const int t = __shfl_up(inc, d); if (lane >= d) inc += t; }
    int pos = inc - n;
#pragma unroll
    for (int b = 0; b < NB; ++b) { unsigned m = G[b];
        while (m) { const int beta = __builtin_ctz(m); const int k = 31 - beta; if (pos < 256) so[pos] = (unsigned short)(64 * (32 * b + k) + lane); ++pos; m &= m - 1u; } }
}

__device__ __forceinline__ void idx_group(const Args& a, LAS unsigned char* lds, int grp, int tid, int lane, int wave) {
    LAS float* sc = (LAS float*)lds;
    const bf16* Z = (const bf16*)(a.ws + WS_Z); const bf16* QI = (const bf16*)(a.ws + WS_QI);
    unsigned short* SEL = (unsigned short*)(a.ws + WS_SEL); int* NSEL = (int*)(a.ws + WS_NSEL);
    const int m0 = grp * 8, b = m0 >> 12, t0 = m0 & 4095, cq = t0 >> 6, nk = 64 * (cq + 1);
    const size_t kb0 = (size_t)b * SEQ;
    if (nk <= 256) {
        for (int u = tid; u < 8 * 256; u += 512) { const int q = u >> 8, s = u & 255; SEL[(size_t)(m0 + q) * 256 + s] = (unsigned short)(s < nk ? s : 0); }
        if (tid < 8) NSEL[m0 + tid] = nk;
        return;
    }
    const int r = lane & 31, hh = lane >> 5;
    const int qsel = (r >> 2) & 1, head = (r & 3) + 4 * (r >> 3);
    bf16x8 af[4][4]; float wv[4][16];
#pragma unroll
    for (int p = 0; p < 4; ++p) { const bf16* qrow = QI + (size_t)(m0 + 2 * p + qsel) * 1024 + head * 64 + 8 * hh;
#pragma unroll
        for (int s = 0; s < 4; ++s) af[p][s] = *(const bf16x8*)(qrow + 16 * s);
        const bf16* wrow = Z + (size_t)(m0 + 2 * p + hh) * ODD_PAD + Z1_WIDX;
        const u32x4 w0 = *(const u32x4*)wrow, w1 = *(const u32x4*)(wrow + 8);
#pragma unroll
        for (int e = 0; e < 4; ++e) { wv[p][2 * e] = bflo(w0[e]); wv[p][2 * e + 1] = bfhi(w0[e]); wv[p][8 + 2 * e] = bflo(w1[e]); wv[p][8 + 2 * e + 1] = bfhi(w1[e]); } }
    const int nkt = nk >> 5;
    bf16x8 bnx[4];
    { const bf16* krow = Z + (kb0 + 32 * wave + r) * ODD_PAD + Z1_KIDX + 8 * hh;
#pragma unroll
      for (int s = 0; s < 4; ++s) bnx[s] = *(const bf16x8*)(krow + 16 * s); }
    for (int kt = wave; kt < nkt; kt += 8) {
        bf16x8 bfr[4];
#pragma unroll
        for (int s = 0; s < 4; ++s) bfr[s] = bnx[s];
        { const int ktn = (kt + 8 < nkt) ? kt + 8 : kt; const bf16* krow = Z + (kb0 + 32 * ktn + r) * ODD_PAD + Z1_KIDX + 8 * hh;
#pragma unroll
          for (int s = 0; s < 4; ++s) bnx[s] = *(const bf16x8*)(krow + 16 * s); }
        __builtin_amdgcn_sched_barrier(0);
#pragma unroll
        for (int p = 0; p < 4; ++p) {
            f32x16 acc;
#pragma unroll
            for (int e = 0; e < 16; ++e) acc[e] = 0.f;
#pragma unroll
            for (int s = 0; s < 4; ++s) acc = __builtin_amdgcn_mfma_f32_32x32x16_bf16(af[p][s], bfr[s], acc, 0, 0, 0);
            float v = 0.f;
#pragma unroll
            for (int e = 0; e < 16; ++e) v += wv[p][e] * fmaxf(acc[e], 0.f);
            sc[(2 * p + hh) * 4096 + 32 * kt + r] = v;
        }
    }
    __syncthreads();
    { unsigned short* so = SEL + (size_t)(m0 + wave) * 256; const LAS float* sq = sc + wave * 4096;
      if (nk <= 2048) select_top256<1>(sq, nk, so, lane); else select_top256<2>(sq, nk, so, lane);
      if (lane == 0) NSEL[m0 + wave] = 256; }
    __syncthreads();
}

__device__ __forceinline__ int rel_bucket(int rel) {
    const int ret = rel > 0 ? 16 : 0; const int n = rel < 0 ? -rel : rel;
    if (n < 8) return ret + n;
    int large = 8 + (int)(logf((float)n / 8.0f) / 3.4657359027997265f * 8.0f);
    large = large < 15 ? large : 15;
    return ret + large;
}
__device__ __forceinline__ unsigned kv_fx(unsigned row) { return ((row & 3u) << 2) | ((row >> 2) & 3u); }
__device__ __forceinline__ unsigned kv_off(unsigned row, unsigned ch) { return 512u * row + 16u * (ch ^ kv_fx(row)); }
typedef short s16x4 __attribute__((ext_vector_type(4)));
__device__ __forceinline__ void attn_queries(const Args& a, LAS unsigned char* lds, int q_begin, int q_end, int tid, int lane, int wave) {
    asm volatile("" : "+v"(lane)); asm volatile("" : "+v"(tid));
    constexpr int WREG = 19840, O_PW = 16384, O_ZW = 16384 + 640, O_SW = 16384 + 640 + 64, O_QW = 16384 + 640 + 64 + 512, LQW = 136, LP = 40, O_BIAS = 8 * WREG;
    static_assert(O_BIAS + 1024 <= LDS_BYTES - 128, "attention LDS map");
    LAS unsigned char* KVc = lds + wave * WREG; LAS bf16* Pw = (LAS bf16*)(KVc + O_PW); LAS float* Zw = (LAS float*)(KVc + O_ZW); LAS unsigned short* SELw = (LAS unsigned short*)(KVc + O_SW); LAS bf16* Qw = (LAS bf16*)(KVc + O_QW); LAS float* BIAS = (LAS float*)(lds + O_BIAS);
    const bf16* QRAW = (const bf16*)(a.ws + WS_QRAW); const bf16* KVN = (const bf16*)(a.ws + WS_KVN);
    const unsigned short* SEL = (const unsigned short*)(a.ws + WS_SEL); const int* NSEL = (const int*)(a.ws + WS_NSEL); const float* MSCQ = (const float*)(a.ws + WS_MSCQ);
    bf16* OBUF = (bf16*)(a.ws + WS_OBUF);
    const int r = lane & 15, g = lane >> 4, part = lane & 31, sub = lane >> 5, hq = r & 7;
    const unsigned q4 = (unsigned)(lane & 15) >> 2, p4 = (unsigned)lane & 3u;
    if (tid < 256) BIAS[tid] = a.in[I_RELB][tid];
    __syncthreads();
    for (int m = q_begin + wave; m < q_end; m += 8) {
        const int t = m & 4095; const size_t kb0 = (size_t)(m >> 12) * SEQ;
        const int nch = __builtin_amdgcn_readfirstlane(NSEL[m]) >> 5;
        const unsigned short* selm = SEL + (size_t)m * 256;
        { const u32x2 sv = *(const u32x2*)((const char*)SEL + ((unsigned)m * 512u + 8u * (unsigned)lane)); *(LAS u32x2*)(SELw + 4 * lane) = sv; }
        asm volatile("" ::: "memory");
        bf16x8 qf[8];
        { u32x4 raw[8]; float ss = 0.f;
#pragma unroll
          for (int s = 0; s < 8; ++s) { raw[s] = *(const u32x4*)((const char*)QRAW + ((unsigned)m * 4096u + (unsigned)(512 * hq + 64 * s + 16 * g)));
#pragma unroll
              for (int e = 0; e < 4; ++e) { const float x0 = bflo(raw[s][e]), x1 = bfhi(raw[s][e]); ss += x0 * x0 + x1 * x1; } }
          ss += __shfl_xor(ss, 16); ss += __shfl_xor(ss, 32);
          const float rstd = __builtin_amdgcn_rsqf(ss * (1.0f / 256.0f) + EPS * (MSCQ[m] + EPS));
#pragma unroll
          for (int s = 0; s < 8; ++s) { const f32x4 g0 = *(const f32x4*)(a.in[I_QN_G] + 32 * s + 8 * g), g1 = *(const f32x4*)(a.in[I_QN_G] + 32 * s + 8 * g + 4);
              u32x4 w; w.x = pk2(bflo(raw[s].x) * rstd * g0.x, bfhi(raw[s].x) * rstd * g0.y); w.y = pk2(bflo(raw[s].y) * rstd * g0.z, bfhi(raw[s].y) * rstd * g0.w);
              w.z = pk2(bflo(raw[s].z) * rstd * g1.x, bfhi(raw[s].z) * rstd * g1.y); w.w = pk2(bflo(raw[s].w) * rstd * g1.z, bfhi(raw[s].w) * rstd * g1.w);
              qf[s] = __builtin_bit_cast(bf16x8, w); } }
        if (r < 8) {
#pragma unroll
            for (int s = 4; s < 8; ++s) *(LAS bf16x8*)(Qw + hq * LQW + 32 * (s - 4) + 8 * g) = qf[s]; }
        asm volatile("" ::: "memory");
        u32x4 pre[16];
        { u32x4 iw[4];
#pragma unroll
          for (int k = 0; k < 4; ++k) iw[k] = *(const LAS u32x4*)(SELw + 8 * k);
#pragma unroll
          for (int i = 0; i < 16; ++i) { const unsigned idx = (iw[i >> 2][i & 3] >> (16 * sub)) & 0xffffu; pre[i] = *(const u32x4*)((const char*)KVN + (((unsigned)kb0 + idx) * 512u + 16u * (unsigned)part)); } }
        f32x4 o[16]; f32x4 zs = (f32x4){0.f, 0.f, 0.f, 0.f};
#pragma unroll
        for (int c2 = 0; c2 < 16; ++c2) o[c2] = (f32x4){0.f, 0.f, 0.f, 0.f};
        const unsigned fxr = kv_fx((unsigned)r);
        for (int c = 0; c < nch; ++c) {
#pragma unroll
            for (int i = 0; i < 16; ++i) *(LAS u32x4*)(KVc + kv_off((unsigned)(2 * i + sub), (unsigned)part)) = pre[i];
            const int kp0 = (int)SELw[32 * c + r], kp1 = (int)SELw[32 * c + 16 + r];
            asm volatile("" ::: "memory");
            if (c + 1 < nch) { u32x4 iw[4];
#pragma unroll
                for (int k = 0; k < 4; ++k) iw[k] = *(const LAS u32x4*)(SELw + 32 * (c + 1) + 8 * k);
#pragma unroll
                for (int i = 0; i < 16; ++i) { const unsigned idx = (iw[i >> 2][i & 3] >> (16 * sub)) & 0xffffu; pre[i] = *(const u32x4*)((const char*)KVN + (((unsigned)kb0 + idx) * 512u + 16u * (unsigned)part)); } }
            f32x4 acc0 = (f32x4){0.f, 0.f, 0.f, 0.f}, acc1 = (f32x4){0.f, 0.f, 0.f, 0.f};
            { const LAS unsigned char* rowp0 = KVc + 512 * r; const LAS unsigned char* rowp1 = rowp0 + 512 * 16;
#pragma unroll
              for (int s = 0; s < 8; ++s) { const unsigned so = 16u * ((unsigned)(4 * s + g) ^ fxr);
                  const bf16x8 k0 = *(const LAS bf16x8*)(rowp0 + so), k1 = *(const LAS bf16x8*)(rowp1 + so);
                  const bf16x8 qs = (s < 4) ? qf[s] : *(const LAS bf16x8*)(Qw + hq * LQW + 32 * (s - 4) + 8 * g);
                  acc0 = __builtin_amdgcn_mfma_f32_16x16x32_bf16(qs, k0, acc0, 0, 0, 0); acc1 = __builtin_amdgcn_mfma_f32_16x16x32_bf16(qs, k1, acc1, 0, 0, 0); } }
            { const int gg = g & 1; const int b0 = rel_bucket(kp0 - t), b1 = rel_bucket(kp1 - t);
              const f32x4 bb0 = *(const LAS f32x4*)(BIAS + b0 * 8 + 4 * gg), bb1 = *(const LAS f32x4*)(BIAS + b1 * 8 + 4 * gg);
              f32x4 p0, p1;
#pragma unroll
              for (int jj = 0; jj < 4; ++jj) { p0[jj] = __expf(acc0[jj] * 0.0625f + bb0[jj] - 8.0f); p1[jj] = __expf(acc1[jj] * 0.0625f + bb1[jj] - 8.0f); }
              zs += p0 + p1;
              if (g < 2) {
#pragma unroll
                  for (int jj = 0; jj < 4; ++jj) { Pw[(4 * g + jj) * LP + r] = f2bf1(p0[jj]); Pw[(4 * g + jj) * LP + 16 + r] = f2bf1(p1[jj]); } } }
            asm volatile("" ::: "memory");
            { const bf16x8 pf = *(const LAS bf16x8*)(Pw + hq * LP + 8 * g);
              LAS unsigned char* kvp = KVc; asm volatile("" : "+v"(kvp));
              const unsigned row0 = 8u * g + q4, row1 = row0 + 4u;
#pragma unroll
              for (int c2 = 0; c2 < 16; ++c2) { const unsigned ch = 2u * c2 + (p4 >> 1);
                  const s16x4 a0 = __builtin_amdgcn_ds_read_tr16_b64_v4i16((LAS s16x4*)(kvp + kv_off(row0, ch) + 8u * (p4 & 1u)));
                  const s16x4 a1 = __builtin_amdgcn_ds_read_tr16_b64_v4i16((LAS s16x4*)(kvp + kv_off(row1, ch) + 8u * (p4 & 1u)));
                  const bf16x8 af = {a0[0], a0[1], a0[2], a0[3], a1[0], a1[1], a1[2], a1[3]};
                  o[c2] = __builtin_amdgcn_mfma_f32_16x16x32_bf16(af, pf, o[c2], 0, 0, 0); } }
            asm volatile("" ::: "memory");
        }
        { const float z0 = row_sum16(zs[0]), z1 = row_sum16(zs[1]), z2 = row_sum16(zs[2]), z3 = row_sum16(zs[3]);
          if (g < 2 && r == 0) { Zw[4 * g] = z0; Zw[4 * g + 1] = z1; Zw[4 * g + 2] = z2; Zw[4 * g + 3] = z3; }
          asm volatile("" ::: "memory");
          const float iz = 1.0f / Zw[hq];
          if (r < 8) { const unsigned oo = (unsigned)m * 4096u + (unsigned)(512 * r + 8 * g);
#pragma unroll
              for (int c2 = 0; c2 < 16; ++c2) { u32x2 w; w.x = pk2(o[c2][0] * iz, o[c2][1] * iz); w.y = pk2(o[c2][2] * iz, o[c2][3] * iz); *(u32x2*)((char*)OBUF + (oo + 32u * c2)) = w; } }
          asm volatile("" ::: "memory"); }
    }
    __syncthreads();
}

__device__ __forceinline__ void uv_project(const Args& a, int u_begin, int u_end, int u_step, int lane) {
    asm volatile("" : "+v"(lane));
    const bf16* OBUF = (const bf16*)(a.ws + WS_OBUF); const bf16* WUVT = (const bf16*)(a.ws + WS_WUVT); bf16* MIX1 = (bf16*)(a.ws + WS_MIX1);
    const int r = lane & 15, g = lane >> 4;
    for (int u = u_begin; u < u_end; u += u_step) { const int h = u & 7, mt = u >> 3;
        bf16x8 of[8];
#pragma unroll
        for (int s = 0; s < 8; ++s) of[s] = *(const bf16x8*)(OBUF + (size_t)(16 * mt + r) * 2048 + 256 * h + 32 * s + 8 * g);
#pragma unroll
        for (int np = 0; np < 4; ++np) { bf16x8 wf[2][8];
#pragma unroll
            for (int q = 0; q < 2; ++q) { const bf16* wr = WUVT + ((size_t)h * 128 + 16 * (2 * np + q) + r) * 256 + 8 * g;
#pragma unroll
                for (int s = 0; s < 8; ++s) wf[q][s] = *(const bf16x8*)(wr + 32 * s); }
            __builtin_amdgcn_sched_barrier(0);
#pragma unroll
            for (int q = 0; q < 2; ++q) { f32x4 acc = (f32x4){0.f, 0.f, 0.f, 0.f};
#pragma unroll
                for (int s = 0; s < 8; ++s) acc = __builtin_amdgcn_mfma_f32_16x16x32_bf16(wf[q][s], of[s], acc, 0, 0, 0);
                u32x2 w; w.x = pk2(acc[0], acc[1]); w.y = pk2(acc[2], acc[3]);
                *(u32x2*)(MIX1 + (size_t)(16 * mt + r) * DM + 1024 + 128 * h + 16 * (2 * np + q) + 4 * g) = w; }
            __builtin_amdgcn_sched_barrier(0); }
    }
}

#ifndef MK_SINGLE
#define MK_SINGLE 1
#endif
#ifndef PG8_SP2
#define PG8_SP2 true
#endif
#ifndef PG8_ALIGN
#define PG8_ALIGN true
#endif

__global__ void __launch_bounds__(512, 2) mk_fwd(Args a) {
    __builtin_assume(__builtin_amdgcn_workitem_id_y() == 0); __builtin_assume(__builtin_amdgcn_workitem_id_z() == 0);
    extern __shared__ __attribute__((aligned(16))) unsigned char lds_raw[];
    LAS unsigned char* lds = (LAS unsigned char*)lds_raw;
    cg::grid_group grid = cg::this_grid();
    const int tid = threadIdx.x, lane = tid & 63, wave = __builtin_amdgcn_readfirstlane(tid >> 6);
    const int G = gridDim.x, bx = blockIdx.x;
    const int gw = bx * 8 + wave, NGW = G * 8;
    unsigned char* ws = a.ws;
    const int lo = a.ph_lo, hi = a.ph_hi;
#define IN(k) (lo <= (k) && (k) < hi)
    volatile LAS unsigned* xst = (volatile LAS unsigned*)(lds + LDS_BYTES - 64);
    if (tid < 16) xst[tid] = 0u;
    __syncthreads();
    const bool fused = (hi - lo) > 1;
    XcdBarrier xbar; xbar.bar = (unsigned*)(a.ws + WS_BAR); xbar.x = 0; xbar.st = xst;
    if (fused) xbar = xcd_barrier_post((unsigned*)(a.ws + WS_BAR), xst);
#define SEAM(k) do { if (IN(k) && IN((k) + 1)) xcd_barrier(xbar); } while (0)
    if (lo < 0) grid.sync();
#ifndef PROBE_REP_MASK
#define PROBE_REP_MASK 0
#endif
#define REP(k) for (int rep_ = 0; rep_ <= ((PROBE_REP_MASK >> (k)) & 1); ++rep_)
#define RSYNC() do { if (rep_) grid.sync(); } while (0)
    bf16* XN = (bf16*)(ws + WS_XN); bf16* Zb = (bf16*)(ws + WS_Z); float* X1 = (float*)(ws + WS_X1); float* SSQ = (float*)(ws + WS_SSQ);

    if (IN(0)) { p0_prologue(a, lds, tid, lane, wave, G); }
    SEAM(0);
    if (IN(1)) { pg8::Gemm g{XN, (const bf16*)(ws + WS_WIN0), M, EVEN_IN, DM, DM, DM}; pg8::StaticOrder S; S.init(M, EVEN_IN, G, bx);
        pg8::EpiBf16 E{Zb, EVEN_IN, Zb, EVEN_IN, 1 << 30, 16, nullptr};
        pg8::gemm_phase<pg8::EpiBf16, PG8_ALIGN, PG8_SP2>(lds, g, S, E); }
    SEAM(1);
    if (IN(2)) {
        for (int it = bx; it < 512; it += G) prep_item<256, false>(a, lds, it, tid, lane, wave);
    }
    SEAM(2);
    if (IN(3)) {
        if (bx < 64) { if (!(a.flags & 1)) scan_item<256, false>(a, lds, bx, tid, lane, wave); }
        else { if (!(a.flags & 2)) { conv_set<1>(a, lds, tid, lane, wave, (bx - 64) * 8 + wave, (G - 64) * 8, (bx - 64) * 512 + tid, (G - 64) * 512);
                conv_set<3>(a, lds, tid, lane, wave, (bx - 64) * 8 + wave, (G - 64) * 8, (bx - 64) * 512 + tid, (G - 64) * 512); }
            __syncthreads();
            for (int it = bx - 64; it < 256; it += G - 64) sgu_item(a, lds, it, tid, lane, wave); }
    }
    SEAM(3);
    if (IN(4)) postnorm_rows<false>(a, gw, NGW, lane);
    SEAM(4);
    if (IN(5)) { pg8::Gemm g{(const bf16*)(ws + WS_MIX0), (const bf16*)(ws + WS_WOUT0), M, DM, DM, DM, DM}; pg8::StaticOrder S; S.init(M, DM, G, bx);
        pg8::EpiRes E{a.in[I_X], X1, DM, XN, SSQ};
        pg8::gemm_phase<pg8::EpiRes, PG8_ALIGN, PG8_SP2>(lds, g, S, E); }
    SEAM(5);
    if (IN(6)) { pg8::Gemm g{XN, (const bf16*)(ws + WS_WGU0), M, 2 * FF, DM, DM, DM}; pg8::StaticOrder S; S.init(M, 2 * FF, G, bx);
        pg8::EpiSwiglu E{Zb, FF, SSQ};
        pg8::gemm_phase<pg8::EpiSwiglu, PG8_ALIGN, PG8_SP2>(lds, g, S, E); }
    SEAM(6);
    if (IN(7)) { pg8::Gemm g{Zb, (const bf16*)(ws + WS_WD0), M, DM, FF, FF, FF}; pg8::StaticOrder S; S.init(M, DM, G, bx);
        pg8::EpiRes E{X1, a.out, DM, XN, SSQ + M};
        pg8::gemm_phase<pg8::EpiRes, PG8_ALIGN, PG8_SP2>(lds, g, S, E); }
    SEAM(7);
    if (IN(8)) { pg8::Gemm g{XN, (const bf16*)(ws + WS_WIN1), M, ODD_PAD, DM, DM, DM}; pg8::StaticOrder S; S.init(M, ODD_PAD, G, bx);
        pg8::EpiBf16 E{Zb, ODD_PAD, Zb, ODD_PAD, 1 << 30, 1 << 30, SSQ + M};
        pg8::gemm_phase<pg8::EpiBf16, PG8_ALIGN, PG8_SP2>(lds, g, S, E); }
    SEAM(8);
    if (IN(9)) {
        for (int it = bx; it < 1024; it += G) prep_item<128, true>(a, lds, it, tid, lane, wave);
        kvn_rows(a, gw, NGW, lane);
        asm volatile("s_waitcnt vmcnt(0)" ::: "memory"); __syncthreads();
        pg8::Gemm g{Zb + Z1_CQ, (const bf16*)(ws + WS_WDSA), M, 3072, 384, ODD_PAD, 384}; pg8::StaticOrder S; S.init(M, 3072, G, bx);
        pg8::EpiBf16 E{(bf16*)(ws + WS_QRAW), 2048, (bf16*)(ws + WS_QI), 1024, 8, 1 << 30, nullptr};
        pg8::gemm_phase<pg8::EpiBf16, PG8_ALIGN, PG8_SP2>(lds, g, S, E);
    }
    SEAM(9);
    if (IN(10)) {
        if (bx < 64) { if (!(a.flags & 1)) scan_item<128, true>(a, lds, bx, tid, lane, wave); }
        else { if (!(a.flags & 2)) conv_set<2>(a, lds, tid, lane, wave, (bx - 64) * 8 + wave, (G - 64) * 8, (bx - 64) * 512 + tid, (G - 64) * 512); }
        { unsigned* qc = (unsigned*)(ws + WS_QCNT) + ((a.flags & 64) ? 16 : 0); LAS int* sh = (LAS int*)(lds + LDS_BYTES - 96);
          __syncthreads();
          for (;;) {
              if (tid == 0) sh[0] = (int)__hip_atomic_fetch_add(qc, 1u, __ATOMIC_RELAXED, __HIP_MEMORY_SCOPE_AGENT);
              __syncthreads();
              const int j = sh[0];
              __syncthreads();
              if (j >= 1024) break;
              const int c = 63 - (j >> 4), w16 = j & 15; const int grp = (w16 >> 3) * 512 + c * 8 + (w16 & 7);
              idx_group(a, lds, grp, tid, lane, wave); } }
    }
    SEAM(10);
    if (IN(12)) {
        postnorm_rows<true>(a, gw, NGW, lane);
        { int qb, qe;
          if (G == 256) { const int x = bx & 7, j = bx >> 3; qb = (x & 1) * SEQ + 32 * ((x >> 1) * 32 + j); qe = qb + 32; }
          else { const int per = (M + G - 1) / G; qb = bx * per; qe = (qb + per < M) ? qb + per : M; }
          attn_queries(a, lds, qb, qe, tid, lane, wave);
          if (G == 256) { asm volatile("s_waitcnt vmcnt(0)" ::: "memory"); __syncthreads(); uv_project(a, (qb >> 4) * 8 + wave, (qb >> 4) * 8 + 16, 8, lane); } }
    }
    SEAM(12);
    if (IN(13)) { if (G != 256) uv_project(a, gw, (M / 16) * 8, NGW, lane); }
    if (G != 256) SEAM(13);
    if (IN(14)) { pg8::Gemm g{(const bf16*)(ws + WS_MIX1), (const bf16*)(ws + WS_WOUT1), M, DM, DM, DM, DM}; pg8::StaticOrder S; S.init(M, DM, G, bx);
        pg8::EpiRes E{a.out, X1, DM, XN, SSQ + 2 * M};
        pg8::gemm_phase<pg8::EpiRes, PG8_ALIGN, PG8_SP2>(lds, g, S, E); }
    SEAM(14);
    if (IN(15)) { pg8::Gemm g{XN, (const bf16*)(ws + WS_WGU1), M, 2 * FF, DM, DM, DM}; pg8::StaticOrder S; S.init(M, 2 * FF, G, bx);
        pg8::EpiSwiglu E{Zb, FF, SSQ + 2 * M};
        pg8::gemm_phase<pg8::EpiSwiglu, PG8_ALIGN, PG8_SP2>(lds, g, S, E); }
    SEAM(15);
    if (IN(16)) { pg8::Gemm g{Zb, (const bf16*)(ws + WS_WD1), M, DM, FF, FF, FF}; pg8::StaticOrder S; S.init(M, DM, G, bx);
        pg8::EpiRes E{X1, a.out, DM, nullptr, nullptr};
        pg8::gemm_phase<pg8::EpiRes, PG8_ALIGN, PG8_SP2>(lds, g, S, E); }
#undef IN
#undef SEAM
}

extern "C" void kernel_launch(void* const* d_in, const int* in_sizes, int n_in, void* d_out, int out_size, void* d_ws, size_t ws_size, hipStream_t stream) {
    static int grid = 0;
    if (grid == 0) {
        if (n_in != 23 || out_size != M * DM || ws_size < WS_END) { fprintf(stderr, "kernel_launch: unexpected shapes (n_in %d out %d ws %zu, need %zu)\n", n_in, out_size, ws_size, (size_t)WS_END); grid = -1; return; }
        int dev = 0, cus = 0, per_cu = 0;
        if (hipGetDevice(&dev) != hipSuccess || hipDeviceGetAttribute(&cus, hipDeviceAttributeMultiprocessorCount, dev) != hipSuccess) { grid = -1; return; }
        if (hipFuncSetAttribute((const void*)mk_fwd, hipFuncAttributeMaxDynamicSharedMemorySize, LDS_BYTES) != hipSuccess) { fprintf(stderr, "kernel_launch: hipFuncSetAttribute failed\n"); grid = -1; return; }
        if (hipOccupancyMaxActiveBlocksPerMultiprocessor(&per_cu, (const void*)mk_fwd, 512, LDS_BYTES) != hipSuccess || per_cu < 1) { fprintf(stderr, "kernel_launch: occupancy query says %d blocks per CU\n", per_cu); (void)hipGetLastError(); grid = -1; return; }
        grid = cus;
        if (grid != 256) fprintf(stderr, "kernel_launch: note: %d CUs (work split assumes 256)\n", grid);
    }
    if (grid < 0) return;
    Args a{};
    for (int i = 0; i < 23; ++i) a.in[i] = (const float*)d_in[i];
    a.out = (float*)d_out; a.ws = (unsigned char*)d_ws;
    if (hipMemsetAsync((unsigned char*)d_ws + WS_BAR, 0, BAR_BYTES, stream) != hipSuccess) { fprintf(stderr, "kernel_launch: hipMemsetAsync failed\n"); return; }
#if MK_SINGLE
    a.ph_lo = 0; a.ph_hi = NPHASES;
    void* args[] = {&a};
    hipError_t e = hipLaunchCooperativeKernel((const void*)mk_fwd, dim3(grid), dim3(512), args, LDS_BYTES, stream);
    if (e != hipSuccess) fprintf(stderr, "kernel_launch: cooperative launch failed: %s\n", hipGetErrorString(e));
#else
#ifndef PROBE_HOST_MASK
#define PROBE_HOST_MASK 0
#endif
#ifndef PROBE_REP_FLAGS
#define PROBE_REP_FLAGS 0
#endif
#ifndef PROBE_REP_COUNT
#define PROBE_REP_COUNT 1
#endif
    for (int p = 0; p < NPHASES; ++p) for (int rep = 0; rep <= (((PROBE_HOST_MASK >> p) & 1) ? PROBE_REP_COUNT : 0); ++rep) { a.ph_lo = p; a.ph_hi = p + 1; a.flags = rep ? PROBE_REP_FLAGS : 0; void* args[] = {&a};
        hipError_t e = hipLaunchCooperativeKernel((const void*)mk_fwd, dim3(grid), dim3(512), args, LDS_BYTES, stream);
        if (e != hipSuccess) { fprintf(stderr, "kernel_launch: launch %d failed: %s\n", p, hipGetErrorString(e)); break; } }
#endif
}
```

Measured before the change: 1.986 ms.

## Batch many memory-path tweaks across GEMM epilogues, weight conversion, norm and attention

```diff
diff --git a/kernel.hip b/kernel.hip
--- a/kernel.hip
+++ b/kernel.hip
@@ -82,7 +82,8 @@
 struct EpiBf16 {
     static constexpr bool PERM = true;
     bf16* O0; int ld0; bf16* O1; int ld1; int split_pn; int gelu_pn; const float* ssq;
-    __device__ __forceinline__ void operator()(const f32x4 (&acc)[2][2][4][2], const Unit& u, int wr, int wc, int fr, int fq) const {
+    __device__ __forceinline__ f32x2 prefetch(const Unit& u, int wr, int lane) const { f32x2 p = {0.f, 0.f}; if (ssq) { p.x = ssq[u.pm * BM + wr * 64 + lane]; p.y = ssq[u.pm * BM + HALF + wr * 64 + lane]; } return p; }
+    __device__ __forceinline__ void operator()(const f32x4 (&acc)[2][2][4][2], const Unit& u, int wr, int wc, int fr, int fq, f32x2 pre) const {
         const int row0 = u.pm * BM + wr * 64 + fr;
         bf16* base = O0; int ldc = ld0; int colt = u.pn * BM;
         if (u.pn >= split_pn) { base = O1; ldc = ld1; colt = (u.pn - split_pn) * BM; }
@@ -92,7 +93,7 @@
         for (int ai = 0; ai < 2; ++ai) { if (u.half >= 0 && u.half != ai) continue;
 #pragma unroll
             for (int m = 0; m < 4; ++m) { const int row = row0 + ai * HALF + m * 16; bf16* rowp = base + (size_t)row * ldc + col0;
-                const float rs = ssq ? __builtin_amdgcn_rsqf(ssq[row] * (1.0f / 2048.0f) + 1e-6f) : 1.0f;
+                const float rs = ssq ? __builtin_amdgcn_rsqf(__shfl(ai ? pre.y : pre.x, 16 * m + fr) * (1.0f / 2048.0f) + 1e-6f) : 1.0f;
 #pragma unroll
                 for (int bj = 0; bj < 2; ++bj) { f32x4 v0 = acc[ai][bj][m][0] * rs, v1 = acc[ai][bj][m][1] * rs;
                     if (act) { f32x2 a = gelu_pk((f32x2){v0[0], v0[1]}), b = gelu_pk((f32x2){v0[2], v0[3]}), c = gelu_pk((f32x2){v1[0], v1[1]}), d = gelu_pk((f32x2){v1[2], v1[3]});
@@ -104,7 +105,8 @@
 struct EpiRes {
     static constexpr bool PERM = true;
     const float* base; float* out; int ldc; bf16* xb; float* ssq;
-    __device__ __forceinline__ void operator()(const f32x4 (&acc)[2][2][4][2], const Unit& u, int wr, int wc, int fr, int fq) const {
+    __device__ __forceinline__ f32x2 prefetch(const Unit&, int, int) const { return (f32x2){0.f, 0.f}; }
+    __device__ __forceinline__ void operator()(const f32x4 (&acc)[2][2][4][2], const Unit& u, int wr, int wc, int fr, int fq, f32x2) const {
         const int row0 = u.pm * BM + wr * 64 + fr, col0 = u.pn * BM + wc * 32 + 8 * fq;
 #pragma unroll
         for (int ai = 0; ai < 2; ++ai) { if (u.half >= 0 && u.half != ai) continue;
@@ -123,13 +125,14 @@
 struct EpiSwiglu {
     static constexpr bool PERM = true;
     bf16* O; int ldc; const float* ssq;
-    __device__ __forceinline__ void operator()(const f32x4 (&acc)[2][2][4][2], const Unit& u, int wr, int wc, int fr, int fq) const {
+    __device__ __forceinline__ f32x2 prefetch(const Unit& u, int wr, int lane) const { f32x2 p; p.x = ssq[u.pm * BM + wr * 64 + lane]; p.y = ssq[u.pm * BM + HALF + wr * 64 + lane]; return p; }
+    __device__ __forceinline__ void operator()(const f32x4 (&acc)[2][2][4][2], const Unit& u, int wr, int wc, int fr, int fq, f32x2 pre) const {
         const int row0 = u.pm * BM + wr * 64 + fr, col0 = u.pn * HALF + wc * 32 + 8 * fq;
 #pragma unroll
         for (int ai = 0; ai < 2; ++ai) { if (u.half >= 0 && u.half != ai) continue;
 #pragma unroll
             for (int m = 0; m < 4; ++m) { const int row = row0 + ai * HALF + m * 16; bf16* rowp = O + (size_t)row * ldc + col0;
-                const float rs = __builtin_amdgcn_rsqf(ssq[row] * (1.0f / 2048.0f) + 1e-6f);
+                const float rs = __builtin_amdgcn_rsqf(__shfl(ai ? pre.y : pre.x, 16 * m + fr) * (1.0f / 2048.0f) + 1e-6f);
                 float r[8];
 #pragma unroll
                 for (int n = 0; n < 2; ++n)
@@ -194,6 +197,7 @@
     for (;;) {
         const bool has_next = S.next(ui + 1, nxt);
         const char* nA = has_next ? (const char*)g.A + (size_t)nxt.pm * tstepA : cA; const char* nB = has_next ? (const char*)g.Bt + (size_t)nxt.pn * tstepB : cB;
+        const f32x2 epre = E.prefetch(cur, wr, lane);
         const int uh = cur.half;
 #define PG8_MMF0(At, B0, B1) do { PG8_MMA(0, 0, At, B0); PG8_MMA(0, 1, At, B1); } while (0)
 #define PG8_MMF1(At, B0, B1) do { PG8_MMA(1, 0, At, B0); PG8_MMA(1, 1, At, B1); } while (0)
@@ -238,7 +242,7 @@
 #undef PG8_MMF1
 #undef PG8_MMN
         if constexpr (ALIGN_EPI) { if (wr == 0) PG8_BAR; }
-        E(acc, cur, wr, wc, fr, fq);
+        E(acc, cur, wr, wc, fr, fq, epre);
         if (!has_next) break;
 #pragma unroll
         for (int a = 0; a < 2; ++a)
@@ -269,7 +273,7 @@
 
 constexpr size_t SZ_WIN0 = (size_t)EVEN_IN * DM * 2, SZ_WOUT0 = (size_t)DM * DM * 2, SZ_WGU = (size_t)2 * FF * DM * 2, SZ_WD = (size_t)DM * FF * 2;
 constexpr size_t SZ_WIN1 = (size_t)ODD_PAD * DM * 2, SZ_WOUT1 = (size_t)DM * DM * 2, SZ_WDSA = (size_t)3072 * 384 * 2, SZ_WUVT = (size_t)8 * 128 * 256 * 2;
-constexpr size_t WS_CTL = 0, CTL_BYTES = 1u << 20, WS_BAR = WS_CTL + 896 * 1024, BAR_BYTES = 16384, WS_SSQ = WS_CTL + 512 * 1024, WS_QCNT = WS_CTL + 640 * 1024;
+constexpr size_t WS_CTL = 0, CTL_BYTES = 1u << 20, WS_BAR = WS_CTL + 896 * 1024, BAR_BYTES = 16384, WS_SSQ = WS_CTL + 512 * 1024, WS_QCNT = WS_CTL + 640 * 1024, WS_SGST = WS_CTL + 704 * 1024;
 constexpr size_t WS_WIN1 = WS_CTL + CTL_BYTES, WS_WOUT1 = WS_WIN1 + SZ_WIN1, WS_WGU1 = WS_WOUT1 + SZ_WOUT1, WS_WD1 = WS_WGU1 + SZ_WGU, WS_WDSA = WS_WD1 + SZ_WD;
 constexpr size_t WS_WUVT = WS_WDSA + SZ_WDSA;
 constexpr size_t WS_B = WS_WUVT + SZ_WUVT;
@@ -281,10 +285,10 @@
 constexpr size_t WS_X1 = WS_Z + (size_t)M * EVEN_IN * 2;
 constexpr size_t WS_RAW = WS_X1 + (size_t)M * DM * 4;
 constexpr size_t WS_MIX0 = WS_RAW + (size_t)M * 1024 * 2;
-constexpr size_t WS_KVN = WS_MIX0, WS_SEL = WS_KVN + (size_t)M * 256 * 2, WS_NSEL = WS_SEL + (size_t)M * 256 * 2, WS_MSCQ = WS_NSEL + (size_t)M * 4;
+constexpr size_t WS_KVN = WS_MIX0, WS_SEL = WS_KVN + (size_t)M * 256 * 2, WS_NSEL = WS_SEL + (size_t)M * 256 * 2, WS_MSCQ = WS_NSEL + (size_t)M * 4, WS_KIDXF = WS_MSCQ + (size_t)M * 4;
 constexpr size_t WS_ROPE = WS_MIX0 + (size_t)M * DM * 2;
 constexpr size_t WS_END = WS_ROPE + (size_t)2 * SEQ * 128 * 4;
-static_assert(WS_MSCQ + (size_t)M * 4 <= WS_ROPE, "layer-1 small buffers fit in MIX0");
+static_assert(WS_KIDXF + (size_t)M * 128 <= WS_ROPE, "layer-1 small buffers fit in MIX0");
 static_assert(WS_END <= 473360896ull, "workspace map exceeds the guaranteed d_ws size");
 
 constexpr int LDS_BYTES = 163840;
@@ -370,16 +374,22 @@
 }
 
 struct TrD { const float* W; const float* ks; bf16* WT; int N, ldd, row_off, mode, k0, n0; };
-__device__ __forceinline__ void tr_set(TrD& d, const float* W, int N, bf16* WT, int ldd, int row_off, int mode, const float* ks, int item) {
-    const int nblk = (N + 63) >> 6, kb = item / nblk, nb = item - kb * nblk;
+#ifndef CONV_NKG
+#define CONV_NKG 4
+#endif
+__device__ __forceinline__ void tr_set(TrD& d, const float* W, int N, bf16* WT, int ldd, int row_off, int mode, const float* ks, int item, bool G8 = false) {
+    const int nblk = (N + 63) >> 6; int kb, nb;
+    if (G8) { constexpr int NKG = CONV_NKG, NNG = 8 / NKG; const int sub = item & 7, grp = item >> 3, nb2 = nblk / NNG, gk = grp / nb2; kb = NKG * gk + sub / NNG; nb = NNG * (grp - gk * nb2) + sub % NNG; }
+    else { kb = item / nblk; nb = item - kb * nblk; }
     d.W = W; d.ks = ks; d.WT = WT; d.N = N; d.ldd = ldd; d.row_off = row_off; d.mode = mode; d.k0 = 64 * kb; d.n0 = 64 * nb;
 }
 __device__ __forceinline__ void tr_load(const TrD& d, f32x4 (&R)[16], int lane) {
     const int n = d.n0 + 4 * (lane & 15); const bool ok = n < d.N;
     const float* p = d.W + (size_t)(d.k0 + (lane >> 4)) * d.N + n;
 #pragma unroll
-    for (int i = 0; i < 16; ++i) R[i] = ok ? *(const f32x4*)(p + (size_t)(4 * i) * d.N) : (f32x4){0.f, 0.f, 0.f, 0.f};
-}
+    for (int i = 0; i < 16; ++i) R[i] = ok ? __builtin_nontemporal_load((const f32x4*)(p + (size_t)(4 * i) * d.N)) : (f32x4){0.f, 0.f, 0.f, 0.f};
+}
+template <bool NT>
 __device__ __forceinline__ void tr_finish(const TrD& d, const f32x4 (&R)[16], LAS float* scr, int lane) {
 #pragma unroll
     for (int i = 0; i < 16; ++i) { const int kk = 4 * i + (lane >> 4); *(LAS f32x4*)(scr + kk * 68 + 4 * (kk >> 3) + 4 * (lane & 15)) = R[i]; }
@@ -392,7 +402,9 @@
         u32x4 o; o.x = pk2(s[0 * 68 + nl] * g0.x, s[1 * 68 + nl] * g0.y); o.y = pk2(s[2 * 68 + nl] * g0.z, s[3 * 68 + nl] * g0.w);
         o.z = pk2(s[4 * 68 + nl] * g1.x, s[5 * 68 + nl] * g1.y); o.w = pk2(s[6 * 68 + nl] * g1.z, s[7 * 68 + nl] * g1.w);
         const int mr = (d.mode == 0) ? n : (256 * (n >> 7) + (n & 127) + (d.mode == 2 ? 128 : 0));
-        if (n < d.N) *(u32x4*)(d.WT + (size_t)(d.row_off + mr) * d.ldd + d.k0 + 8 * c) = o; }
+        if (n < d.N) { u32x4* dst = (u32x4*)(d.WT + (size_t)(d.row_off + mr) * d.ldd + d.k0 + 8 * c);
+            if (d.mode == 3) { const int ng = d.row_off + n, kf = d.k0 + 8 * c;
+                dst = (u32x4*)d.WT + ((size_t)((ng >> 4) * (d.ldd >> 5) + (kf >> 5)) * 64 + 16 * ((kf >> 3) & 3) + (ng & 15)); } if (NT) __builtin_nontemporal_store(o, dst); else *dst = o; } }
     LDS_WAIT(); asm volatile("" ::: "memory");
 }
 __device__ __forceinline__ void rms_row_to_bf16(const float* xrow, const float* gain, bf16* orow, int lane) {
@@ -407,7 +419,23 @@
 }
 __device__ __forceinline__ void norm_rows(const float* X, const float* gain, bf16* XN, int gw, int NGW, int lane) {
     asm volatile("" : "+v"(lane));
-    for (int m = gw; m < M; m += NGW) rms_row_to_bf16(X + (size_t)m * DM, gain, XN + (size_t)m * DM, lane);
+    const f32x4* gr = (const f32x4*)gain + lane;
+    for (int m0 = gw; m0 < M; m0 += 4 * NGW) {
+        f32x4 v[4][8];
+#pragma unroll
+        for (int q = 0; q < 4; ++q) { const int m = (m0 + q * NGW < M) ? m0 + q * NGW : m0; const f32x4* xr = (const f32x4*)(X + (size_t)m * DM) + lane;
+#pragma unroll
+            for (int j = 0; j < 8; ++j) v[q][j] = xr[64 * j]; }
+#pragma unroll
+        for (int q = 0; q < 4; ++q) { const int m = m0 + q * NGW; if (m >= M) break;
+            float s = 0.f;
+#pragma unroll
+            for (int j = 0; j < 8; ++j) s += (v[q][j].x * v[q][j].x + v[q][j].y * v[q][j].y) + (v[q][j].z * v[q][j].z + v[q][j].w * v[q][j].w);
+            const float rstd = __builtin_amdgcn_rsqf(wave_sum(s) * (1.0f / DM) + EPS);
+            u32x2* o8 = (u32x2*)(XN + (size_t)m * DM) + lane;
+#pragma unroll
+            for (int j = 0; j < 8; ++j) { const f32x4 gg = gr[64 * j]; u32x2 w; w.x = pk2(v[q][j].x * rstd * gg.x, v[q][j].y * rstd * gg.y); w.y = pk2(v[q][j].z * rstd * gg.z, v[q][j].w * rstd * gg.w); o8[64 * j] = w; } }
+    }
 }
 
 
@@ -418,42 +446,42 @@
                   J_UQ = (384 / 64) * (2048 / 64), J_QI = (384 / 64) * (1024 / 64), J_UV = 8 * (256 / 64) * (128 / 64);
     const float* wg = a.in[I_WG]; const float* wu = a.in[I_WU]; const float* wd = a.in[I_WD];
     if (r < 0) return false;
-    if (SET == 0) { if (r >= J_IN0) return false; tr_set(d, a.in[I_EV_WIN], EVEN_IN, (bf16*)(ws + WS_WIN0), DM, 0, 0, nullptr, r); return true; }
+    if (SET == 0) { if (r >= J_IN0) return false; tr_set(d, a.in[I_EV_WIN], EVEN_IN, (bf16*)(ws + WS_WIN0), DM, 0, 0, nullptr, r, true); return true; }
     if (SET == 1) {
-        if (r < J_SQ) { tr_set(d, a.in[I_EV_WOUT], DM, (bf16*)(ws + WS_WOUT0), DM, 0, 0, nullptr, r); return true; } r -= J_SQ;
-        if (r < J_GU) { tr_set(d, wg, FF, (bf16*)(ws + WS_WGU0), DM, 0, 1, a.in[I_LN_FFN], r); return true; } r -= J_GU;
-        if (r < J_GU) { tr_set(d, wu, FF, (bf16*)(ws + WS_WGU0), DM, 0, 2, a.in[I_LN_FFN], r); return true; } r -= J_GU;
-        if (r < J_DN) { tr_set(d, wd, DM, (bf16*)(ws + WS_WD0), FF, 0, 0, nullptr, r); return true; } r -= J_DN;
-        if (r < J_IN1) { tr_set(d, a.in[I_OD_WIN], ODD_IN, (bf16*)(ws + WS_WIN1), DM, 0, 0, a.in[I_LN_MIX] + DM, r); return true; } r -= J_IN1;
+        if (r < J_SQ) { tr_set(d, a.in[I_EV_WOUT], DM, (bf16*)(ws + WS_WOUT0), DM, 0, 0, nullptr, r, true); return true; } r -= J_SQ;
+        if (r < J_GU) { tr_set(d, wg, FF, (bf16*)(ws + WS_WGU0), DM, 0, 1, a.in[I_LN_FFN], r, true); return true; } r -= J_GU;
+        if (r < J_GU) { tr_set(d, wu, FF, (bf16*)(ws + WS_WGU0), DM, 0, 2, a.in[I_LN_FFN], r, true); return true; } r -= J_GU;
+        if (r < J_DN) { tr_set(d, wd, DM, (bf16*)(ws + WS_WD0), FF, 0, 0, nullptr, r, true); return true; } r -= J_DN;
+        if (r < J_IN1) { tr_set(d, a.in[I_OD_WIN], ODD_IN, (bf16*)(ws + WS_WIN1), DM, 0, 0, a.in[I_LN_MIX] + DM, r, true); return true; } r -= J_IN1;
         if (r < J_UQ) { tr_set(d, a.in[I_W_UQ], 2048, (bf16*)(ws + WS_WDSA), 384, 0, 0, a.in[I_CQ_G], r); return true; } r -= J_UQ;
         if (r < J_QI) { tr_set(d, a.in[I_W_QIDX], 1024, (bf16*)(ws + WS_WDSA), 384, 2048, 0, a.in[I_CQ_G], r); return true; }
         return false; }
     if (SET == 3) {
-        if (r < J_GU) { tr_set(d, wg + (size_t)DM * FF, FF, (bf16*)(ws + WS_WGU1), DM, 0, 1, a.in[I_LN_FFN] + DM, r); return true; } r -= J_GU;
-        if (r < J_GU) { tr_set(d, wu + (size_t)DM * FF, FF, (bf16*)(ws + WS_WGU1), DM, 0, 2, a.in[I_LN_FFN] + DM, r); return true; }
+        if (r < J_GU) { tr_set(d, wg + (size_t)DM * FF, FF, (bf16*)(ws + WS_WGU1), DM, 0, 1, a.in[I_LN_FFN] + DM, r, true); return true; } r -= J_GU;
+        if (r < J_GU) { tr_set(d, wu + (size_t)DM * FF, FF, (bf16*)(ws + WS_WGU1), DM, 0, 2, a.in[I_LN_FFN] + DM, r, true); return true; }
         return false; }
-    if (r < J_DN) { tr_set(d, wd + (size_t)FF * DM, DM, (bf16*)(ws + WS_WD1), FF, 0, 0, nullptr, r); return true; } r -= J_DN;
-    if (r < J_SQ) { tr_set(d, a.in[I_OD_WOUT], DM, (bf16*)(ws + WS_WOUT1), DM, 0, 0, nullptr, r); return true; } r -= J_SQ;
-    if (r < J_UV) { const int h = r >> 3; tr_set(d, a.in[I_W_UV] + (size_t)h * 256 * 128, 128, (bf16*)(ws + WS_WUVT), 256, 128 * h, 0, nullptr, r & 7); return true; }
+    if (r < J_DN) { tr_set(d, wd + (size_t)FF * DM, DM, (bf16*)(ws + WS_WD1), FF, 0, 0, nullptr, r, true); return true; } r -= J_DN;
+    if (r < J_SQ) { tr_set(d, a.in[I_OD_WOUT], DM, (bf16*)(ws + WS_WOUT1), DM, 0, 0, nullptr, r, true); return true; } r -= J_SQ;
+    if (r < J_UV) { const int h = r >> 3; tr_set(d, a.in[I_W_UV] + (size_t)h * 256 * 128, 128, (bf16*)(ws + WS_WUVT), 256, 128 * h, 3, nullptr, r & 7); return true; }
     return false;
 }
 template <int SET>
-__device__ __forceinline__ void conv_set(const Args& a, LAS unsigned char* lds, int tid, int lane, int wave, int gwv, int ngw, int gth, int nth) {
+__device__ __forceinline__ void conv_set(const Args& a, LAS unsigned char* lds, int tid, int lane, int wave, int gwv, int ngw, int gth, int nth, int base = 0, int lim = 1 << 30) {
     LAS float* scr = (LAS float*)(lds + wave * 17920);
     asm volatile("" : "+v"(lane));
     TrD d0, d1; f32x4 R0[16], R1[16];
-    int it = gwv; bool v0 = conv_desc<SET>(a, it, d0);
+    int it = base + gwv; bool v0 = it < lim && conv_desc<SET>(a, it, d0);
     if (v0) tr_load(d0, R0, lane);
     while (v0) {
-        const bool v1 = conv_desc<SET>(a, it + ngw, d1);
+        const bool v1 = it + ngw < lim && conv_desc<SET>(a, it + ngw, d1);
         if (v1) tr_load(d1, R1, lane);
-        tr_finish(d0, R0, scr, lane);
+        tr_finish<SET != 0>(d0, R0, scr, lane);
         if (!v1) break;
-        it += 2 * ngw; v0 = conv_desc<SET>(a, it, d0);
+        it += 2 * ngw; v0 = it < lim && conv_desc<SET>(a, it, d0);
         if (v0) tr_load(d0, R0, lane);
-        tr_finish(d1, R1, scr, lane);
-    }
-    if (SET == 1) {
+        tr_finish<SET != 0>(d1, R1, scr, lane);
+    }
+    if (SET == 1 && nth > 0) {
         const size_t n16 = (size_t)(ODD_PAD - ODD_IN) * DM * 2 / 16; u32x4* p = (u32x4*)((bf16*)(a.ws + WS_WIN1) + (size_t)ODD_IN * DM);
         for (size_t i = gth; i < n16; i += nth) p[i] = (u32x4){0u, 0u, 0u, 0u}; }
 }
@@ -555,13 +583,14 @@
     for (int k = 0; k < DV / 32; ++k) { const int t = wave + 8 * k, ti = t & 3, te = t >> 2;
         const f32x4 o = mma_tile(VT + 16 * te * LT, LT, Pm + 16 * ti * LT, LT, 2, (f32x4){0.f, 0.f, 0.f, 0.f}, r, g);
         u32x2 w; w.x = pk2(o[0], o[1]); w.y = pk2(o[2], o[3]);
-        *(u32x2*)(RAW + (t0 + 16 * ti + r) * 1024 + h * DV + 16 * te + 4 * g) = w; }
+        ((u32x2*)RAW)[(((size_t)item * (DV / 16) + te) * 4 + ti) * 64 + lane] = w; }
     { bf16* QEg = (bf16*)(a.ws + WS_QE) + (size_t)item * 64 * DK; bf16* KSTg = (bf16*)(a.ws + WS_KST) + (size_t)item * DK * 64; bf16* VTTg = (bf16*)(a.ws + WS_VTT) + (size_t)item * DV * 64;
 #pragma unroll
       for (int k = 0; k < DK / 64; ++k) { const int u = tid + 512 * k; const int i = u / (DK / 8), cc = u % (DK / 8);
           *(u32x4*)(QEg + (size_t)u * 8) = *(const LAS u32x4*)(Qe + i * LQ + 8 * cc);
           const int d = u >> 3, c8 = u & 7;
-          *(u32x4*)(KSTg + (size_t)u * 8) = *(const LAS u32x4*)(KsT + d * LT + 8 * c8);
+          { const int fr = u & 15, fg = (u >> 4) & 3, fs = (u >> 6) & 1, fd = u >> 7;
+            *(u32x4*)(KSTg + (size_t)u * 8) = *(const LAS u32x4*)(KsT + (16 * fd + fr) * LT + 8 * (4 * fs + fg)); }
           *(u32x4*)(VTTg + (size_t)u * 8) = *(const LAS u32x4*)(VT + d * LT + 8 * c8); }
       if (HG && tid < 128) ((float*)(a.ws + WS_DEC))[(size_t)item * 128 + tid] = TAB[tid]; }
     __syncthreads();
@@ -586,19 +615,25 @@
     const int dbase = wave * (DK / 8), ti = wave >> 1, te = wave & 1;
     const size_t tok0 = (size_t)b * SEQ;
     bf16* outp = RAW + (tok0 + 16 * ti + r) * 1024 + h * DV + sl * 32 + 16 * te + 4 * g;
-    const bf16* inp = (const bf16*)(a.ws + WS_INTRA) + (tok0 + 16 * ti + r) * 1024 + h * DV + sl * 32 + 16 * te + 4 * g;
-    u32x4 rqeA[NU], rksA[NU], rvtA, rqeB[NU], rksB[NU], rvtB; u32x2 rinA, rinB; f32x4 rdecA[DT], rdecB[DT];
+    const char* inb = (const char*)(a.ws + WS_INTRA) + ((size_t)(bh * 64) * (DV / 16) + 2 * sl) * 2048;
+    const unsigned inl = (unsigned)((te * 4 + ti) * 64 + lane) * 8u;
+    u32x4 rqeA[NU], rksA[NU], rvtA, rqeB[NU], rksB[NU], rvtB, rqeC[NU], rksC[NU], rvtC, rqeD[NU], rksD[NU], rvtD; u32x2 rinA, rinB, rinC, rinD; f32x4 rdecA[DT], rdecB[DT], rdecC[DT], rdecD[DT];
+#define SCAN_LOAD_K(c_, rks) do { \
+        _Pragma("unroll") for (int dt = 0; dt < DT; ++dt) _Pragma("unroll") for (int s2 = 0; s2 < 2; ++s2) \
+            rks[2 * dt + s2] = *(const u32x4*)(KSTg + (size_t)(c_) * DK * 64 + (size_t)((((dbase >> 4) + dt) * 2 + s2) * 64 + lane) * 8); \
+    } while (0)
 #define SCAN_LOAD(c_, rqe, rks, rvt, rin, rdec) do { \
         _Pragma("unroll") for (int k = 0; k < NU; ++k) { const int u = tid + 512 * k; \
-            rqe[k] = *(const u32x4*)(QEg + (size_t)(c_) * 64 * DK + (size_t)u * 8); rks[k] = *(const u32x4*)(KSTg + (size_t)(c_) * DK * 64 + (size_t)u * 8); } \
+            rqe[k] = *(const u32x4*)(QEg + (size_t)(c_) * 64 * DK + (size_t)u * 8); } \
+          \
         if (tid < 256) rvt = *(const u32x4*)(VTTg + (size_t)(c_) * DV * 64 + (size_t)tid * 8); \
-        rin = *(const u32x2*)(inp + (size_t)(c_) * 64 * 1024); \
+        rin = *(const u32x2*)(inb + (size_t)(c_) * (DV / 16) * 2048 + inl); \
         if (HG) { _Pragma("unroll") for (int dt = 0; dt < DT; ++dt) rdec[dt] = *(const f32x4*)(DECg + (size_t)(c_) * 128 + dbase + 16 * dt + 4 * g); } \
     } while (0)
 #define SCAN_STEP(c_, rqe, rks, rvt, rin, rdec) do { \
           \
         _Pragma("unroll") for (int k = 0; k < NU; ++k) { const int u = tid + 512 * k; const int i = u / (DK / 8), cc = u % (DK / 8); \
-            *(LAS u32x4*)(Qe + i * LQ + 8 * cc) = rqe[k]; *(LAS u32x4*)(KsT + (u >> 3) * LT + 8 * (u & 7)) = rks[k]; } \
+            *(LAS u32x4*)(Qe + i * LQ + 8 * cc) = rqe[k]; } \
         if (tid < 256) *(LAS u32x4*)(VT + (tid >> 3) * LT + 8 * (tid & 7)) = rvt; \
         _Pragma("unroll") for (int dt = 0; dt < DT; ++dt) \
             _Pragma("unroll") for (int et = 0; et < 2; ++et) { u32x2 w; w.x = pk2(st[dt][et][0], st[dt][et][1]); w.y = pk2(st[dt][et][2], st[dt][et][3]); \
@@ -606,7 +641,7 @@
         const u32x2 inx = rin; f32x4 dec[DT]; \
         _Pragma("unroll") for (int dt = 0; dt < DT; ++dt) dec[dt] = HG ? rdec[dt] : (f32x4){0.f, 0.f, 0.f, 0.f}; \
         LDS_BAR(); \
-        if ((c_) + 2 < 64) SCAN_LOAD((c_) + 2, rqe, rks, rvt, rin, rdec); \
+        if ((c_) + 4 < 64) SCAN_LOAD((c_) + 4, rqe, rks, rvt, rin, rdec); \
           \
         const f32x4 accc = mma_tile(STb + 16 * te * LQ, LQ, Qe + 16 * ti * LQ, LQ, KS, (f32x4){0.f, 0.f, 0.f, 0.f}, r, g); \
         { const float xi = HG ? 1.0f : TAB[16 * ti + r + 1]; \
@@ -614,24 +649,60 @@
           *(u32x2*)(outp + (size_t)(c_) * 64 * 1024) = w; } \
           \
         const float g64 = HG ? 1.0f : TAB[64]; \
-        _Pragma("unroll") for (int dt = 0; dt < DT; ++dt) \
-            _Pragma("unroll") for (int et = 0; et < 2; ++et) { const int d0 = dbase + 16 * dt; \
-                const f32x4 dd = HG ? dec[dt] : (f32x4){g64, g64, g64, g64}; \
-                st[dt][et] = mma_tile(KsT + d0 * LT, LT, VT + 16 * et * LT, LT, 2, st[dt][et] * dd, r, g); } \
+        { bf16x8 vfr[2][2]; \
+          _Pragma("unroll") for (int et = 0; et < 2; ++et) _Pragma("unroll") for (int s2 = 0; s2 < 2; ++s2) vfr[et][s2] = *(const LAS bf16x8*)(VT + (16 * et + r) * LT + 8 * g + 32 * s2); \
+          _Pragma("unroll") for (int dt = 0; dt < DT; ++dt) \
+            _Pragma("unroll") for (int et = 0; et < 2; ++et) { \
+                const f32x4 dd = HG ? dec[dt] : (f32x4){g64, g64, g64, g64}; f32x4 acc = st[dt][et] * dd; \
+                _Pragma("unroll") for (int s2 = 0; s2 < 2; ++s2) acc = __builtin_amdgcn_mfma_f32_16x16x32_bf16(__builtin_bit_cast(bf16x8, rks[2 * dt + s2]), vfr[et][s2], acc, 0, 0, 0); \
+                st[dt][et] = acc; } } \
+        if ((c_) + 4 < 64) SCAN_LOAD_K((c_) + 4, rks);        \
         LDS_BAR(); \
     } while (0)
     SCAN_LOAD(0, rqeA, rksA, rvtA, rinA, rdecA);
+    SCAN_LOAD_K(0, rksA);
     SCAN_LOAD(1, rqeB, rksB, rvtB, rinB, rdecB);
-    __syncthreads();
-    for (int c = 0; c < 64; c += 2) {
+    SCAN_LOAD_K(1, rksB);
+    SCAN_LOAD(2, rqeC, rksC, rvtC, rinC, rdecC);
+    SCAN_LOAD_K(2, rksC);
+    SCAN_LOAD(3, rqeD, rksD, rvtD, rinD, rdecD);
+    SCAN_LOAD_K(3, rksD);
+    __syncthreads();
+    for (int c = 0; c < 64; c += 4) {
         SCAN_STEP(c, rqeA, rksA, rvtA, rinA, rdecA);
         SCAN_STEP(c + 1, rqeB, rksB, rvtB, rinB, rdecB);
+        SCAN_STEP(c + 2, rqeC, rksC, rvtC, rinC, rdecC);
+        SCAN_STEP(c + 3, rqeD, rksD, rvtD, rinD, rdecD);
     }
 #undef SCAN_STEP
 #undef SCAN_LOAD
-    __syncthreads();
-}
-
+#undef SCAN_LOAD_K
+    __syncthreads();
+}
+
+__device__ __forceinline__ void sgu_stats_rows(const Args& a, int gw, int NGW, int lane) {
+    asm volatile("" : "+v"(lane));
+    const bf16* Z = (const bf16*)(a.ws + WS_Z); float* SG = (float*)(a.ws + WS_SGST);
+    for (int m0 = gw; m0 < M; m0 += 4 * NGW) {
+        u32x4 p0[4], p1[4];
+#pragma unroll
+        for (int q = 0; q < 4; ++q) { const int m = (m0 + q * NGW < M) ? m0 + q * NGW : m0; const bf16* zr = Z + (size_t)m * EVEN_IN + 5120;
+            p0[q] = *(const u32x4*)(zr + lane * 8); p1[q] = *(const u32x4*)(zr + 512 + lane * 8); }
+#pragma unroll
+        for (int q = 0; q < 4; ++q) { const int m = m0 + q * NGW; if (m >= M) break;
+            float x[16];
+#pragma unroll
+            for (int e = 0; e < 4; ++e) { x[2 * e] = bflo(p0[q][e]); x[2 * e + 1] = bfhi(p0[q][e]); x[8 + 2 * e] = bflo(p1[q][e]); x[8 + 2 * e + 1] = bfhi(p1[q][e]); }
+            float s = 0.f;
+#pragma unroll
+            for (int e = 0; e < 16; ++e) s += x[e];
+            const float mean = wave_sum(s) * (1.0f / 1024.0f); float qq = 0.f;
+#pragma unroll
+            for (int e = 0; e < 16; ++e) { const float dd = x[e] - mean; qq += dd * dd; }
+            const float var = wave_sum(qq) * (1.0f / 1024.0f);
+            if (lane == 0) { SG[2 * m] = mean; SG[2 * m + 1] = __builtin_amdgcn_rsqf(var + EPS); } }
+    }
+}
 __device__ __forceinline__ void sgu_item(const Args& a, LAS unsigned char* lds, int item, int tid, int lane, int wave) {
     constexpr int LW = 136;
     constexpr int O_W = 0, O_V = O_W + 128 * LW * 2, O_ST = O_V + 256 * LW * 2;
@@ -645,26 +716,7 @@
           const bool ok = (j0 >> 6) <= (i >> 6);
           u32x4 o; o.x = ok ? pk2(w0.x, w0.y) : 0u; o.y = ok ? pk2(w0.z, w0.w) : 0u; o.z = ok ? pk2(w1.x, w1.y) : 0u; o.w = ok ? pk2(w1.z, w1.w) : 0u;
           *(LAS u32x4*)(Wm + i * LW + j0) = o; } }
-#pragma unroll 1
-    for (int half = 0; half < 4; ++half) {
-        u32x4 p0[4], p1[4];
-#pragma unroll
-        for (int tt = 0; tt < 4; ++tt) { const int j = wave * 16 + half * 4 + tt; const bf16* zr = Z + (tok0 + j) * EVEN_IN + 5120;
-            p0[tt] = *(const u32x4*)(zr + lane * 8); p1[tt] = *(const u32x4*)(zr + 512 + lane * 8); }
-        __builtin_amdgcn_sched_barrier(0);
-#pragma unroll
-        for (int tt = 0; tt < 4; ++tt) { const int j = wave * 16 + half * 4 + tt;
-            float x[16];
-#pragma unroll
-            for (int e = 0; e < 4; ++e) { x[2 * e] = bflo(p0[tt][e]); x[2 * e + 1] = bfhi(p0[tt][e]); x[8 + 2 * e] = bflo(p1[tt][e]); x[8 + 2 * e + 1] = bfhi(p1[tt][e]); }
-            float s = 0.f;
-#pragma unroll
-            for (int e = 0; e < 16; ++e) s += x[e];
-            const float mean = wave_sum(s) * (1.0f / 1024.0f); float q = 0.f;
-#pragma unroll
-            for (int e = 0; e < 16; ++e) { const float dd = x[e] - mean; q += dd * dd; }
-            const float var = wave_sum(q) * (1.0f / 1024.0f);
-            if (lane == 0) { ST[2 * j] = mean; ST[2 * j + 1] = __builtin_amdgcn_rsqf(var + EPS); } } }
+    if (tid < 64) { const f32x4 sv = *(const f32x4*)((const float*)(a.ws + WS_SGST) + 2 * tok0 + 4 * tid); *(LAS f32x4*)(ST + 4 * tid) = sv; }
     __syncthreads();
     { const float* lng = a.in[I_SGU_LNG] + 256 * grp; const float* lnb = a.in[I_SGU_LNB] + 256 * grp;
       u32x4 pv[8];
@@ -705,14 +757,14 @@
     if (HG) {
 #pragma unroll
         for (int e = 0; e < 4; ++e) ng[e] = *(const f32x4*)(a.in[I_HG_NG] + 16 * lane + 4 * e); }
-    for (int m0 = gw; m0 < M; m0 += 2 * NGW) {
-        u32x4 p0[2], p1[2], g0[2], g1[2];
-#pragma unroll
-        for (int q = 0; q < 2; ++q) { const int m = (m0 + q * NGW < M) ? m0 + q * NGW : m0;
+    for (int m0 = gw; m0 < M; m0 += 4 * NGW) {
+        u32x4 p0[4], p1[4], g0[4], g1[4];
+#pragma unroll
+        for (int q = 0; q < 4; ++q) { const int m = (m0 + q * NGW < M) ? m0 + q * NGW : m0;
             const bf16* rr = RAW + (size_t)m * 1024 + 16 * lane; const bf16* gr = Z + (size_t)m * ldz + 3072 + 16 * lane;
             p0[q] = *(const u32x4*)rr; p1[q] = *(const u32x4*)(rr + 8); g0[q] = *(const u32x4*)gr; g1[q] = *(const u32x4*)(gr + 8); }
 #pragma unroll
-        for (int q = 0; q < 2; ++q) { const int m = m0 + q * NGW; if (m >= M) break;
+        for (int q = 0; q < 4; ++q) { const int m = m0 + q * NGW; if (m >= M) break;
             float x[16], gt[16];
 #pragma unroll
             for (int e = 0; e < 4; ++e) { x[2 * e] = bflo(p0[q][e]); x[2 * e + 1] = bfhi(p0[q][e]); x[8 + 2 * e] = bflo(p1[q][e]); x[8 + 2 * e + 1] = bfhi(p1[q][e]);
@@ -732,17 +784,27 @@
 __device__ __forceinline__ void kvn_rows(const Args& a, int gw, int NGW, int lane) {
     asm volatile("" : "+v"(lane));
     const bf16* Z = (const bf16*)(a.ws + WS_Z); bf16* KVN = (bf16*)(a.ws + WS_KVN);
-    for (int m = gw; m < M; m += NGW) {
-        const u32x2 p = *(const u32x2*)(Z + (size_t)m * ODD_PAD + Z1_CKV + 4 * lane);
-        const float x0 = bflo(p.x), x1 = bfhi(p.x), x2 = bflo(p.y), x3 = bfhi(p.y);
-        const float rstd = __builtin_amdgcn_rsqf(wave_sum(x0 * x0 + x1 * x1 + x2 * x2 + x3 * x3) * (1.0f / 256.0f) + EPS);
-        const f32x4 gg = *(const f32x4*)(a.in[I_CKV_G] + 4 * lane);
-        u32x2 w; w.x = pk2(x0 * rstd * gg.x, x1 * rstd * gg.y); w.y = pk2(x2 * rstd * gg.z, x3 * rstd * gg.w);
-        *(u32x2*)(KVN + (size_t)m * 256 + 4 * lane) = w;
-        { const bf16* cr = Z + (size_t)m * ODD_PAD + Z1_CQ; float s = 0.f;
-#pragma unroll
-          for (int e = 0; e < 6; ++e) { const float x = bf2f(cr[lane + 64 * e]); s += x * x; }
-          s = wave_sum(s) * (1.0f / 384.0f); if (lane == 0) ((float*)(a.ws + WS_MSCQ))[m] = s; }
+    const f32x4 gg = *(const f32x4*)(a.in[I_CKV_G] + 4 * lane);
+    for (int m0 = gw; m0 < M; m0 += 4 * NGW) {
+        u32x2 p[4]; unsigned short cqv[4][6]; u32x4 kx[4];
+#pragma unroll
+        for (int q = 0; q < 4; ++q) { const int m = (m0 + q * NGW < M) ? m0 + q * NGW : m0;
+            p[q] = *(const u32x2*)(Z + (size_t)m * ODD_PAD + Z1_CKV + 4 * lane);
+            kx[q] = *(const u32x4*)(Z + (size_t)m * ODD_PAD + Z1_KIDX + 8 * (lane & 7));
+            const unsigned short* cr = (const unsigned short*)(Z + (size_t)m * ODD_PAD + Z1_CQ);
+#pragma unroll
+            for (int e = 0; e < 6; ++e) cqv[q][e] = cr[lane + 64 * e]; }
+#pragma unroll
+        for (int q = 0; q < 4; ++q) { const int m = m0 + q * NGW; if (m >= M) break;
+            const float x0 = bflo(p[q].x), x1 = bfhi(p[q].x), x2 = bflo(p[q].y), x3 = bfhi(p[q].y);
+            const float rstd = __builtin_amdgcn_rsqf(wave_sum(x0 * x0 + x1 * x1 + x2 * x2 + x3 * x3) * (1.0f / 256.0f) + EPS);
+            u32x2 w; w.x = pk2(x0 * rstd * gg.x, x1 * rstd * gg.y); w.y = pk2(x2 * rstd * gg.z, x3 * rstd * gg.w);
+            *(u32x2*)(KVN + (size_t)m * 256 + 4 * lane) = w;
+            if (lane < 8) *(u32x4*)((bf16*)(a.ws + WS_KIDXF) + ((size_t)((m >> 5) * 4 + (lane >> 1)) * 64 + 32 * (lane & 1) + (m & 31)) * 8) = kx[q];
+            { float s = 0.f;
+#pragma unroll
+              for (int e = 0; e < 6; ++e) { const float x = __builtin_bit_cast(float, (unsigned)cqv[q][e] << 16); s += x * x; }
+              s = wave_sum(s) * (1.0f / 384.0f); if (lane == 0) ((float*)(a.ws + WS_MSCQ))[m] = s; } }
     }
 }
 
@@ -846,16 +908,17 @@
         for (int e = 0; e < 4; ++e) { wv[p][2 * e] = bflo(w0[e]); wv[p][2 * e + 1] = bfhi(w0[e]); wv[p][8 + 2 * e] = bflo(w1[e]); wv[p][8 + 2 * e + 1] = bfhi(w1[e]); } }
     const int nkt = nk >> 5;
     bf16x8 bnx[4];
-    { const bf16* krow = Z + (kb0 + 32 * wave + r) * ODD_PAD + Z1_KIDX + 8 * hh;
-#pragma unroll
-      for (int s = 0; s < 4; ++s) bnx[s] = *(const bf16x8*)(krow + 16 * s); }
+    const bf16* KF = (const bf16*)(a.ws + WS_KIDXF) + (size_t)(kb0 >> 5) * 4 * 64 * 8 + (size_t)lane * 8;
+    {
+#pragma unroll
+      for (int s = 0; s < 4; ++s) bnx[s] = *(const bf16x8*)(KF + (size_t)(wave * 4 + s) * 512); }
     for (int kt = wave; kt < nkt; kt += 8) {
         bf16x8 bfr[4];
 #pragma unroll
         for (int s = 0; s < 4; ++s) bfr[s] = bnx[s];
-        { const int ktn = (kt + 8 < nkt) ? kt + 8 : kt; const bf16* krow = Z + (kb0 + 32 * ktn + r) * ODD_PAD + Z1_KIDX + 8 * hh;
-#pragma unroll
-          for (int s = 0; s < 4; ++s) bnx[s] = *(const bf16x8*)(krow + 16 * s); }
+        { const int ktn = (kt + 8 < nkt) ? kt + 8 : kt;
+#pragma unroll
+          for (int s = 0; s < 4; ++s) bnx[s] = *(const bf16x8*)(KF + (size_t)(ktn * 4 + s) * 512); }
         __builtin_amdgcn_sched_barrier(0);
 #pragma unroll
         for (int p = 0; p < 4; ++p) {
@@ -884,37 +947,49 @@
     large = large < 15 ? large : 15;
     return ret + large;
 }
-__device__ __forceinline__ unsigned kv_fx(unsigned row) { return ((row & 3u) << 2) | ((row >> 2) & 3u); }
+__device__ __forceinline__ unsigned kv_fx(unsigned row) { return ((row & 3u) << 1) | ((((row >> 2) ^ (row >> 3)) & 1u) << 3) | ((row >> 3) & 1u); }
 __device__ __forceinline__ unsigned kv_off(unsigned row, unsigned ch) { return 512u * row + 16u * (ch ^ kv_fx(row)); }
 typedef short s16x4 __attribute__((ext_vector_type(4)));
+#ifndef PVB
+#define PVB 4
+#endif
 __device__ __forceinline__ void attn_queries(const Args& a, LAS unsigned char* lds, int q_begin, int q_end, int tid, int lane, int wave) {
     asm volatile("" : "+v"(lane)); asm volatile("" : "+v"(tid));
-    constexpr int WREG = 19840, O_PW = 16384, O_ZW = 16384 + 640, O_SW = 16384 + 640 + 64, O_QW = 16384 + 640 + 64 + 512, LQW = 136, LP = 40, O_BIAS = 8 * WREG;
-    static_assert(O_BIAS + 1024 <= LDS_BYTES - 128, "attention LDS map");
-    LAS unsigned char* KVc = lds + wave * WREG; LAS bf16* Pw = (LAS bf16*)(KVc + O_PW); LAS float* Zw = (LAS float*)(KVc + O_ZW); LAS unsigned short* SELw = (LAS unsigned short*)(KVc + O_SW); LAS bf16* Qw = (LAS bf16*)(KVc + O_QW); LAS float* BIAS = (LAS float*)(lds + O_BIAS);
+    constexpr int WREG = 20160, O_PW = 16384, O_ZW = 16384 + 640, O_SW = 16384 + 640 + 64, O_QW = 16384 + 640 + 64 + 512, O_BK = O_QW + 2304, LQW = 144, LP = 40, O_BIAS = 8 * WREG;
+    static_assert(O_BK + 256 <= WREG, "attention LDS map (wave region)");
+    static_assert(O_BIAS + 2048 <= LDS_BYTES - 128, "attention LDS map");
+    LAS unsigned char* KVc = lds + wave * WREG; LAS bf16* Pw = (LAS bf16*)(KVc + O_PW); LAS float* Zw = (LAS float*)(KVc + O_ZW); LAS unsigned short* SELw = (LAS unsigned short*)(KVc + O_SW); LAS bf16* Qw = (LAS bf16*)(KVc + O_QW); LAS unsigned char* BKw = KVc + O_BK; LAS float* BIAS = (LAS float*)(lds + O_BIAS); LAS float* GQ = BIAS + 256;
     const bf16* QRAW = (const bf16*)(a.ws + WS_QRAW); const bf16* KVN = (const bf16*)(a.ws + WS_KVN);
     const unsigned short* SEL = (const unsigned short*)(a.ws + WS_SEL); const int* NSEL = (const int*)(a.ws + WS_NSEL); const float* MSCQ = (const float*)(a.ws + WS_MSCQ);
     bf16* OBUF = (bf16*)(a.ws + WS_OBUF);
     const int r = lane & 15, g = lane >> 4, part = lane & 31, sub = lane >> 5, hq = r & 7;
-    const unsigned q4 = (unsigned)(lane & 15) >> 2, p4 = (unsigned)lane & 3u;
-    if (tid < 256) BIAS[tid] = a.in[I_RELB][tid];
+    const unsigned q4 = (unsigned)(lane & 15) >> 2, p4 = (unsigned)lane & 3u, sh16 = 16u * (unsigned)sub, part16 = 16u * (unsigned)part;
+    if (tid < 256) { BIAS[tid] = (a.in[I_RELB][tid] - 8.0f) * 1.4426950408889634f; GQ[tid] = a.in[I_QN_G][tid]; }
     __syncthreads();
     for (int m = q_begin + wave; m < q_end; m += 8) {
-        const int t = m & 4095; const size_t kb0 = (size_t)(m >> 12) * SEQ;
+        const int t = m & 4095; const char* kvb = (const char*)KVN + (size_t)(m >> 12) * SEQ * 512;
         const int nch = __builtin_amdgcn_readfirstlane(NSEL[m]) >> 5;
         const unsigned short* selm = SEL + (size_t)m * 256;
-        { const u32x2 sv = *(const u32x2*)((const char*)SEL + ((unsigned)m * 512u + 8u * (unsigned)lane)); *(LAS u32x2*)(SELw + 4 * lane) = sv; }
+        u32x4 raw[8];
+        const u32x2 sv = *(const u32x2*)((const char*)SEL + ((unsigned)m * 512u + 8u * (unsigned)lane));
+#pragma unroll
+        for (int s = 0; s < 8; ++s) raw[s] = *(const u32x4*)((const char*)QRAW + ((unsigned)m * 4096u + (unsigned)(512 * hq + 64 * s + 16 * g)));
+        const float mscq = MSCQ[m];
+        __builtin_amdgcn_sched_barrier(0);
+        { *(LAS u32x2*)(SELw + 4 * lane) = sv;
+          const unsigned bk = (unsigned)rel_bucket((int)(sv.x & 0xffffu) - t) | ((unsigned)rel_bucket((int)(sv.x >> 16) - t) << 8) | ((unsigned)rel_bucket((int)(sv.y & 0xffffu) - t) << 16) | ((unsigned)rel_bucket((int)(sv.y >> 16) - t) << 24);
+          *(LAS unsigned*)(BKw + 4 * lane) = bk; }
         asm volatile("" ::: "memory");
         bf16x8 qf[8];
-        { u32x4 raw[8]; float ss = 0.f;
-#pragma unroll
-          for (int s = 0; s < 8; ++s) { raw[s] = *(const u32x4*)((const char*)QRAW + ((unsigned)m * 4096u + (unsigned)(512 * hq + 64 * s + 16 * g)));
+        { float ss = 0.f;
+#pragma unroll
+          for (int s = 0; s < 8; ++s) {
 #pragma unroll
               for (int e = 0; e < 4; ++e) { const float x0 = bflo(raw[s][e]), x1 = bfhi(raw[s][e]); ss += x0 * x0 + x1 * x1; } }
           ss += __shfl_xor(ss, 16); ss += __shfl_xor(ss, 32);
-          const float rstd = __builtin_amdgcn_rsqf(ss * (1.0f / 256.0f) + EPS * (MSCQ[m] + EPS));
-#pragma unroll
-          for (int s = 0; s < 8; ++s) { const f32x4 g0 = *(const f32x4*)(a.in[I_QN_G] + 32 * s + 8 * g), g1 = *(const f32x4*)(a.in[I_QN_G] + 32 * s + 8 * g + 4);
+          const float rstd = __builtin_amdgcn_rsqf(ss * (1.0f / 256.0f) + EPS * (mscq + EPS));
+#pragma unroll
+          for (int s = 0; s < 8; ++s) { const f32x4 g0 = *(const LAS f32x4*)(GQ + 32 * s + 8 * g), g1 = *(const LAS f32x4*)(GQ + 32 * s + 8 * g + 4);
               u32x4 w; w.x = pk2(bflo(raw[s].x) * rstd * g0.x, bfhi(raw[s].x) * rstd * g0.y); w.y = pk2(bflo(raw[s].y) * rstd * g0.z, bfhi(raw[s].y) * rstd * g0.w);
               w.z = pk2(bflo(raw[s].z) * rstd * g1.x, bfhi(raw[s].z) * rstd * g1.y); w.w = pk2(bflo(raw[s].w) * rstd * g1.z, bfhi(raw[s].w) * rstd * g1.w);
               qf[s] = __builtin_bit_cast(bf16x8, w); } }
@@ -927,7 +1002,7 @@
 #pragma unroll
           for (int k = 0; k < 4; ++k) iw[k] = *(const LAS u32x4*)(SELw + 8 * k);
 #pragma unroll
-          for (int i = 0; i < 16; ++i) { const unsigned idx = (iw[i >> 2][i & 3] >> (16 * sub)) & 0xffffu; pre[i] = *(const u32x4*)((const char*)KVN + (((unsigned)kb0 + idx) * 512u + 16u * (unsigned)part)); } }
+          for (int i = 0; i < 16; ++i) { const unsigned idx = __builtin_amdgcn_ubfe(iw[i >> 2][i & 3], sh16, 16u); pre[i] = *(const u32x4*)(kvb + ((idx << 9) | part16)); } }
         f32x4 o[16]; f32x4 zs = (f32x4){0.f, 0.f, 0.f, 0.f};
 #pragma unroll
         for (int c2 = 0; c2 < 16; ++c2) o[c2] = (f32x4){0.f, 0.f, 0.f, 0.f};
@@ -935,13 +1010,13 @@
         for (int c = 0; c < nch; ++c) {
 #pragma unroll
             for (int i = 0; i < 16; ++i) *(LAS u32x4*)(KVc + kv_off((unsigned)(2 * i + sub), (unsigned)part)) = pre[i];
-            const int kp0 = (int)SELw[32 * c + r], kp1 = (int)SELw[32 * c + 16 + r];
+            const int b0 = (int)BKw[32 * c + r], b1 = (int)BKw[32 * c + 16 + r];
             asm volatile("" ::: "memory");
             if (c + 1 < nch) { u32x4 iw[4];
 #pragma unroll
                 for (int k = 0; k < 4; ++k) iw[k] = *(const LAS u32x4*)(SELw + 32 * (c + 1) + 8 * k);
 #pragma unroll
-                for (int i = 0; i < 16; ++i) { const unsigned idx = (iw[i >> 2][i & 3] >> (16 * sub)) & 0xffffu; pre[i] = *(const u32x4*)((const char*)KVN + (((unsigned)kb0 + idx) * 512u + 16u * (unsigned)part)); } }
+                for (int i = 0; i < 16; ++i) { const unsigned idx = __builtin_amdgcn_ubfe(iw[i >> 2][i & 3], sh16, 16u); pre[i] = *(const u32x4*)(kvb + ((idx << 9) | part16)); } }
             f32x4 acc0 = (f32x4){0.f, 0.f, 0.f, 0.f}, acc1 = (f32x4){0.f, 0.f, 0.f, 0.f};
             { const LAS unsigned char* rowp0 = KVc + 512 * r; const LAS unsigned char* rowp1 = rowp0 + 512 * 16;
 #pragma unroll
@@ -949,11 +1024,11 @@
                   const bf16x8 k0 = *(const LAS bf16x8*)(rowp0 + so), k1 = *(const LAS bf16x8*)(rowp1 + so);
                   const bf16x8 qs = (s < 4) ? qf[s] : *(const LAS bf16x8*)(Qw + hq * LQW + 32 * (s - 4) + 8 * g);
                   acc0 = __builtin_amdgcn_mfma_f32_16x16x32_bf16(qs, k0, acc0, 0, 0, 0); acc1 = __builtin_amdgcn_mfma_f32_16x16x32_bf16(qs, k1, acc1, 0, 0, 0); } }
-            { const int gg = g & 1; const int b0 = rel_bucket(kp0 - t), b1 = rel_bucket(kp1 - t);
+            { const int gg = g & 1;
               const f32x4 bb0 = *(const LAS f32x4*)(BIAS + b0 * 8 + 4 * gg), bb1 = *(const LAS f32x4*)(BIAS + b1 * 8 + 4 * gg);
               f32x4 p0, p1;
 #pragma unroll
-              for (int jj = 0; jj < 4; ++jj) { p0[jj] = __expf(acc0[jj] * 0.0625f + bb0[jj] - 8.0f); p1[jj] = __expf(acc1[jj] * 0.0625f + bb1[jj] - 8.0f); }
+              for (int jj = 0; jj < 4; ++jj) { p0[jj] = __builtin_amdgcn_exp2f(__builtin_fmaf(acc0[jj], 0.0625f * 1.4426950408889634f, bb0[jj])); p1[jj] = __builtin_amdgcn_exp2f(__builtin_fmaf(acc1[jj], 0.0625f * 1.4426950408889634f, bb1[jj])); }
               zs += p0 + p1;
               if (g < 2) {
 #pragma unroll
@@ -963,25 +1038,63 @@
               LAS unsigned char* kvp = KVc; asm volatile("" : "+v"(kvp));
               const unsigned row0 = 8u * g + q4, row1 = row0 + 4u;
 #pragma unroll
-              for (int c2 = 0; c2 < 16; ++c2) { const unsigned ch = 2u * c2 + (p4 >> 1);
-                  const s16x4 a0 = __builtin_amdgcn_ds_read_tr16_b64_v4i16((LAS s16x4*)(kvp + kv_off(row0, ch) + 8u * (p4 & 1u)));
-                  const s16x4 a1 = __builtin_amdgcn_ds_read_tr16_b64_v4i16((LAS s16x4*)(kvp + kv_off(row1, ch) + 8u * (p4 & 1u)));
-                  const bf16x8 af = {a0[0], a0[1], a0[2], a0[3], a1[0], a1[1], a1[2], a1[3]};
-                  o[c2] = __builtin_amdgcn_mfma_f32_16x16x32_bf16(af, pf, o[c2], 0, 0, 0); } }
+              for (int cb = 0; cb < 8; cb += 2) { s16x4 a0[4], a1[4];
+#pragma unroll
+                  for (int q = 0; q < 2; ++q) { const unsigned ch = 2u * (cb + q) + (p4 >> 1);
+                      LAS unsigned char* p0a = kvp + kv_off(row0, ch) + 8u * (p4 & 1u); LAS unsigned char* p1a = kvp + kv_off(row1, ch) + 8u * (p4 & 1u);
+                      a0[q] = __builtin_amdgcn_ds_read_tr16_b64_v4i16((LAS s16x4*)p0a); a1[q] = __builtin_amdgcn_ds_read_tr16_b64_v4i16((LAS s16x4*)p1a);
+                      a0[2 + q] = __builtin_amdgcn_ds_read_tr16_b64_v4i16((LAS s16x4*)(p0a + 256)); a1[2 + q] = __builtin_amdgcn_ds_read_tr16_b64_v4i16((LAS s16x4*)(p1a + 256)); }
+                  __builtin_amdgcn_sched_barrier(0);
+#pragma unroll
+                  for (int q = 0; q < 4; ++q) { const int c2 = cb + (q & 1) + 8 * (q >> 1); const bf16x8 af = {a0[q][0], a0[q][1], a0[q][2], a0[q][3], a1[q][0], a1[q][1], a1[q][2], a1[q][3]};
+                      o[c2] = __builtin_amdgcn_mfma_f32_16x16x32_bf16(af, pf, o[c2], 0, 0, 0); }
+                  __builtin_amdgcn_sched_barrier(0); } }
             asm volatile("" ::: "memory");
         }
         { const float z0 = row_sum16(zs[0]), z1 = row_sum16(zs[1]), z2 = row_sum16(zs[2]), z3 = row_sum16(zs[3]);
           if (g < 2 && r == 0) { Zw[4 * g] = z0; Zw[4 * g + 1] = z1; Zw[4 * g + 2] = z2; Zw[4 * g + 3] = z3; }
           asm volatile("" ::: "memory");
           const float iz = 1.0f / Zw[hq];
-          if (r < 8) { const unsigned oo = (unsigned)m * 4096u + (unsigned)(512 * r + 8 * g);
-#pragma unroll
-              for (int c2 = 0; c2 < 16; ++c2) { u32x2 w; w.x = pk2(o[c2][0] * iz, o[c2][1] * iz); w.y = pk2(o[c2][2] * iz, o[c2][3] * iz); *(u32x2*)((char*)OBUF + (oo + 32u * c2)) = w; } }
+          unsigned l2 = (unsigned)lane; asm volatile("" : "+v"(l2));
+          LAS unsigned char* ob = KVc;
+          if (r < 8) { LAS unsigned char* op = ob + 544u * (l2 & 15u) + 8u * (l2 >> 4);
+#pragma unroll
+              for (int c2 = 0; c2 < 16; ++c2) { u32x2 w; w.x = pk2(o[c2][0] * iz, o[c2][1] * iz); w.y = pk2(o[c2][2] * iz, o[c2][3] * iz); *(LAS u32x2*)(op + 32 * c2) = w; } }
+          asm volatile("" ::: "memory");
+#pragma unroll
+          for (int i = 0; i < 4; ++i) { const unsigned ci = l2 + 64u * i; const u32x4 w = *(const LAS u32x4*)(ob + 544u * (ci >> 5) + 16u * (ci & 31u));
+              *(u32x4*)((char*)OBUF + ((unsigned)m * 4096u + 16u * ci)) = w; }
           asm volatile("" ::: "memory"); }
     }
     __syncthreads();
 }
 
+__device__ __forceinline__ void uv_project_pair(const Args& a, int mt0, int h, int lane) {
+    asm volatile("" : "+v"(lane));
+    const bf16* OBUF = (const bf16*)(a.ws + WS_OBUF); const bf16* WUVT = (const bf16*)(a.ws + WS_WUVT); bf16* MIX1 = (bf16*)(a.ws + WS_MIX1);
+    const int r = lane & 15, g = lane >> 4;
+    bf16x8 of[2][8];
+#pragma unroll
+    for (int t = 0; t < 2; ++t)
+#pragma unroll
+        for (int s = 0; s < 8; ++s) of[t][s] = *(const bf16x8*)(OBUF + (size_t)(16 * (mt0 + t) + r) * 2048 + 256 * h + 32 * s + 8 * g);
+#pragma unroll 1
+    for (int np = 0; np < 4; ++np) { bf16x8 wf[2][8];
+#pragma unroll
+        for (int q = 0; q < 2; ++q) { const bf16* wr = WUVT + ((size_t)((h * 8 + 2 * np + q) * 8) * 64 + lane) * 8;
+#pragma unroll
+            for (int s = 0; s < 8; ++s) wf[q][s] = *(const bf16x8*)(wr + 512 * s); }
+        __builtin_amdgcn_sched_barrier(0);
+#pragma unroll
+        for (int t = 0; t < 2; ++t)
+#pragma unroll
+            for (int q = 0; q < 2; ++q) { f32x4 acc = (f32x4){0.f, 0.f, 0.f, 0.f};
+#pragma unroll
+                for (int s = 0; s < 8; ++s) acc = __builtin_amdgcn_mfma_f32_16x16x32_bf16(wf[q][s], of[t][s], acc, 0, 0, 0);
+                u32x2 w; w.x = pk2(acc[0], acc[1]); w.y = pk2(acc[2], acc[3]);
+                *(u32x2*)(MIX1 + (size_t)(16 * (mt0 + t) + r) * DM + 1024 + 128 * h + 16 * (2 * np + q) + 4 * g) = w; }
+        __builtin_amdgcn_sched_barrier(0); }
+}
 __device__ __forceinline__ void uv_project(const Args& a, int u_begin, int u_end, int u_step, int lane) {
     asm volatile("" : "+v"(lane));
     const bf16* OBUF = (const bf16*)(a.ws + WS_OBUF); const bf16* WUVT = (const bf16*)(a.ws + WS_WUVT); bf16* MIX1 = (bf16*)(a.ws + WS_MIX1);
@@ -993,9 +1106,9 @@
 #pragma unroll
         for (int np = 0; np < 4; ++np) { bf16x8 wf[2][8];
 #pragma unroll
-            for (int q = 0; q < 2; ++q) { const bf16* wr = WUVT + ((size_t)h * 128 + 16 * (2 * np + q) + r) * 256 + 8 * g;
-#pragma unroll
-                for (int s = 0; s < 8; ++s) wf[q][s] = *(const bf16x8*)(wr + 32 * s); }
+            for (int q = 0; q < 2; ++q) { const bf16* wr = WUVT + ((size_t)((h * 8 + 2 * np + q) * 8) * 64 + lane) * 8;
+#pragma unroll
+                for (int s = 0; s < 8; ++s) wf[q][s] = *(const bf16x8*)(wr + 512 * s); }
             __builtin_amdgcn_sched_barrier(0);
 #pragma unroll
             for (int q = 0; q < 2; ++q) { f32x4 acc = (f32x4){0.f, 0.f, 0.f, 0.f};
@@ -1009,6 +1122,9 @@
 
 #ifndef MK_SINGLE
 #define MK_SINGLE 1
+#endif
+#ifndef J3_P3
+#define J3_P3 4224
 #endif
 #ifndef PG8_SP2
 #define PG8_SP2 true
@@ -1051,12 +1167,13 @@
     SEAM(1);
     if (IN(2)) {
         for (int it = bx; it < 512; it += G) prep_item<256, false>(a, lds, it, tid, lane, wave);
+        sgu_stats_rows(a, gw, NGW, lane);
     }
     SEAM(2);
     if (IN(3)) {
         if (bx < 64) { if (!(a.flags & 1)) scan_item<256, false>(a, lds, bx, tid, lane, wave); }
         else { if (!(a.flags & 2)) { conv_set<1>(a, lds, tid, lane, wave, (bx - 64) * 8 + wave, (G - 64) * 8, (bx - 64) * 512 + tid, (G - 64) * 512);
-                conv_set<3>(a, lds, tid, lane, wave, (bx - 64) * 8 + wave, (G - 64) * 8, (bx - 64) * 512 + tid, (G - 64) * 512); }
+                conv_set<3>(a, lds, tid, lane, wave, (bx - 64) * 8 + wave, (G - 64) * 8, (bx - 64) * 512 + tid, (G - 64) * 512, 0, J3_P3); }
             __syncthreads();
             for (int it = bx - 64; it < 256; it += G - 64) sgu_item(a, lds, it, tid, lane, wave); }
     }
@@ -1090,7 +1207,8 @@
     SEAM(9);
     if (IN(10)) {
         if (bx < 64) { if (!(a.flags & 1)) scan_item<128, true>(a, lds, bx, tid, lane, wave); }
-        else { if (!(a.flags & 2)) conv_set<2>(a, lds, tid, lane, wave, (bx - 64) * 8 + wave, (G - 64) * 8, (bx - 64) * 512 + tid, (G - 64) * 512); }
+        else { if (!(a.flags & 2)) { conv_set<3>(a, lds, tid, lane, wave, (bx - 64) * 8 + wave, (G - 64) * 8, 0, 0, J3_P3, 1 << 30);
+                conv_set<2>(a, lds, tid, lane, wave, (bx - 64) * 8 + wave, (G - 64) * 8, (bx - 64) * 512 + tid, (G - 64) * 512); } }
         { unsigned* qc = (unsigned*)(ws + WS_QCNT) + ((a.flags & 64) ? 16 : 0); LAS int* sh = (LAS int*)(lds + LDS_BYTES - 96);
           __syncthreads();
           for (;;) {
@@ -1109,7 +1227,7 @@
           if (G == 256) { const int x = bx & 7, j = bx >> 3; qb = (x & 1) * SEQ + 32 * ((x >> 1) * 32 + j); qe = qb + 32; }
           else { const int per = (M + G - 1) / G; qb = bx * per; qe = (qb + per < M) ? qb + per : M; }
           attn_queries(a, lds, qb, qe, tid, lane, wave);
-          if (G == 256) { asm volatile("s_waitcnt vmcnt(0)" ::: "memory"); __syncthreads(); uv_project(a, (qb >> 4) * 8 + wave, (qb >> 4) * 8 + 16, 8, lane); } }
+          if (G == 256) { asm volatile("s_waitcnt vmcnt(0)" ::: "memory"); __syncthreads(); uv_project_pair(a, qb >> 4, wave, lane); } }
     }
     SEAM(12);
     if (IN(13)) { if (G != 256) uv_project(a, gw, (M / 16) * 8, NGW, lane); }
```

New measurement: 1.848 ms, median of 3. -7.0%, faster.
